# Performance work log

Hardware: AMD Instinct MI355X
Metric: run time of the kernel (lower is better)

## Reference

```python
"""Hybrid decoder trunk: 4 interleaved layers alternating two causal token mixers.

Layer i uses mixer (i mod 2): even layers = widened short gated convolution mixer (LFM2 style),
odd layers = widened dilated sliding-window attention (LongNet mixture of dilations) with QK-norm
and a T5 relative-position bias table shared by all attention layers. Each layer is a single
pre-RMSNorm residual sub-layer whose branch carries a Mamba-style SiLU gate path.

Inputs:  x (BATCH, SEQ, D_MODEL) float32 plus per-layer weights (see setup_inputs).
Output:  (BATCH, SEQ, D_MODEL) residual stream after DEPTH layers.
"""
import math
import jax, jax.numpy as jnp
from jax import lax

D_MODEL = 1024
BATCH = 4
SEQ = 4096
DEPTH = 4

N_MIXERS = 2
CONV_EXPAND = 2
CONV_WIDTH = D_MODEL * CONV_EXPAND
CONV_K = 3
HEAD_DIM = 64
HEADS_PER_GROUP = D_MODEL // HEAD_DIM
DILATED_GROUPS = ((128, 1), (512, 4), (2048, 16))
N_GROUPS = len(DILATED_GROUPS)
ATTN_WIDTH = HEADS_PER_GROUP * HEAD_DIM
QKV_COLS = N_GROUPS * 3 * ATTN_WIDTH
BLOCK = 128
N_BUCKETS = 32
MAX_DISTANCE = 2048
EPS = 1e-6
N_CONV_LAYERS = (DEPTH + 1) // 2
N_ATTN_LAYERS = DEPTH // 2


def rms_norm(x, g):
    xf = x.astype(jnp.float32)
    y = xf * lax.rsqrt(jnp.mean(xf * xf, axis=-1, keepdims=True) + EPS)
    return (y * g.astype(jnp.float32)).astype(x.dtype)


def t5_bucket(dist):
    """Causal T5 bucket of a non-negative token distance (int32)."""
    max_exact = N_BUCKETS // 2
    d = jnp.maximum(dist, 1).astype(jnp.float32)
    large = max_exact + (jnp.log(d / max_exact) / math.log(MAX_DISTANCE / max_exact)
                         * (N_BUCKETS - max_exact)).astype(jnp.int32)
    large = jnp.minimum(large, N_BUCKETS - 1)
    return jnp.where(dist < max_exact, dist, large)


def short_conv_mixer(h, w_in, w_conv, w_out):
    """y = W_out( silu(z) * B * conv3(C * u) ), causal depthwise width-3 conv.
    h: (B,S,D); w_in: (D, 4*E); w_conv: (K, E); w_out: (E, D)."""
    S = h.shape[1]
    proj = h @ w_in
    b_gate, c_gate, u, z = jnp.split(proj, 4, axis=-1)
    v = c_gate * u
    vp = jnp.pad(v, ((0, 0), (CONV_K - 1, 0), (0, 0)))
    conv = sum(w_conv[k] * vp[:, k:k + S] for k in range(CONV_K))
    y = b_gate * conv * jax.nn.silu(z)
    return y @ w_out


def dilated_group_attention(q, k, v, bias_tab, window, dilation):
    """Causal dilated sliding-window attention for one head group.
    Query t attends to keys t - dilation*j, j = 0..window/dilation, gathered by stride:
    the sequence is split into `dilation` residue classes, each a dense sub-sequence on which
    the pattern is a causal local window, evaluated with banded 128-query blocks.
    q,k,v: (B,S,H,Dh); bias_tab: (N_BUCKETS, H).
    Returns out (B,S,H,Dh) and log softmax denominator lse (B,S,H) in float32."""
    B, S, H, Dh = q.shape
    L = S // dilation
    nb = -(-L // BLOCK)
    Lp = nb * BLOCK
    span = window // dilation

    def to_sub(t):
        t = t.reshape(B, L, dilation, H, Dh).transpose(0, 2, 3, 1, 4)
        t = jnp.pad(t, ((0, 0), (0, 0), (0, 0), (0, Lp - L), (0, 0)))
        return t.reshape(B, dilation, H, nb, BLOCK, Dh)

    def band(t):
        prev = jnp.pad(t, ((0, 0), (0, 0), (0, 0), (1, 0), (0, 0), (0, 0)))[:, :, :, :-1]
        return jnp.concatenate([prev, t], axis=4)

    qs = to_sub(q)
    kb = band(to_sub(k))
    vb = band(to_sub(v))
    logits = jnp.einsum('brhnqd,brhnkd->brhnqk', qs, kb).astype(jnp.float32) * (HEAD_DIM ** -0.5)

    a = jnp.arange(BLOCK)[:, None]
    kk = jnp.arange(2 * BLOCK)[None, :]
    step = BLOCK + a - kk
    blk = jnp.arange(nb)[:, None, None]
    key_pos = (blk - 1) * BLOCK + kk[None]
    valid = (step >= 0) & (step <= span) & (key_pos >= 0)
    bucket = t5_bucket(jnp.clip(step, 0, span) * dilation)
    bias = bias_tab.astype(jnp.float32)[bucket].transpose(2, 0, 1)[:, None]

    logits = jnp.where(valid, logits + bias, -jnp.inf)
    lse = jax.nn.logsumexp(logits, axis=-1)
    probs = jnp.exp(logits - lse[..., None])
    out = jnp.einsum('brhnqk,brhnkd->brhnqd', probs.astype(v.dtype), vb)

    out = out.reshape(B, dilation, H, Lp, Dh)[:, :, :, :L]
    out = out.transpose(0, 3, 1, 2, 4).reshape(B, S, H, Dh)
    lse = lse.reshape(B, dilation, H, Lp)[:, :, :, :L]
    lse = lse.transpose(0, 3, 1, 2).reshape(B, S, H)
    return out, lse


def dilated_attention_mixer(h, w_in, q_gain, k_gain, w_out, rel_bias):
    """Single combined projection -> 3 dilation groups (q,k,v each) + SiLU gate path.
    Group outputs of the same head slot are merged weighted by their softmax denominators.
    h: (B,S,D); w_in: (D, QKV_COLS + ATTN_WIDTH); q_gain/k_gain: (G, Dh);
    w_out: (ATTN_WIDTH, D); rel_bias: (N_BUCKETS, G*H)."""
    B, S, _ = h.shape
    proj = h @ w_in
    qkv = proj[..., :QKV_COLS].reshape(B, S, N_GROUPS, 3, HEADS_PER_GROUP, HEAD_DIM)
    z = proj[..., QKV_COLS:]
    outs, lses = [], []
    for g, (window, dilation) in enumerate(DILATED_GROUPS):
        q = rms_norm(qkv[:, :, g, 0], q_gain[g])
        k = rms_norm(qkv[:, :, g, 1], k_gain[g])
        bias_g = rel_bias[:, g * HEADS_PER_GROUP:(g + 1) * HEADS_PER_GROUP]
        o, l = dilated_group_attention(q, k, qkv[:, :, g, 2], bias_g, window, dilation)
        outs.append(o)
        lses.append(l)
    alpha = jax.nn.softmax(jnp.stack(lses, axis=0), axis=0)
    o = jnp.sum(alpha[..., None] * jnp.stack(outs, axis=0).astype(jnp.float32), axis=0)
    y = o.reshape(B, S, ATTN_WIDTH).astype(h.dtype) * jax.nn.silu(z)
    return y @ w_out


def setup_inputs(seed: int = 0) -> dict:
    key = jax.random.key(seed)
    ks = jax.random.split(key, 12)
    f32 = jnp.float32
    nc, na = N_CONV_LAYERS, N_ATTN_LAYERS
    x = jax.random.normal(ks[0], (BATCH, SEQ, D_MODEL), f32)
    conv_norm = 1.0 + 0.1 * jax.random.normal(ks[1], (nc, D_MODEL), f32)
    conv_w_in = jax.random.normal(ks[2], (nc, D_MODEL, 4 * CONV_WIDTH), f32) * D_MODEL ** -0.5
    conv_w = jax.random.normal(ks[3], (nc, CONV_K, CONV_WIDTH), f32) * CONV_K ** -0.5
    conv_w_out = jax.random.normal(ks[4], (nc, CONV_WIDTH, D_MODEL), f32) * CONV_WIDTH ** -0.5
    attn_norm = 1.0 + 0.1 * jax.random.normal(ks[5], (na, D_MODEL), f32)
    attn_w_in = jax.random.normal(ks[6], (na, D_MODEL, QKV_COLS + ATTN_WIDTH), f32) * D_MODEL ** -0.5
    attn_q_gain = 1.0 + 0.1 * jax.random.normal(ks[7], (na, N_GROUPS, HEAD_DIM), f32)
    attn_k_gain = 1.0 + 0.1 * jax.random.normal(ks[8], (na, N_GROUPS, HEAD_DIM), f32)
    attn_w_out = jax.random.normal(ks[9], (na, ATTN_WIDTH, D_MODEL), f32) * ATTN_WIDTH ** -0.5
    rel_bias = 0.5 * jax.random.normal(ks[10], (N_BUCKETS, N_GROUPS * HEADS_PER_GROUP), f32)
    return {"x": x, "conv_norm": conv_norm, "conv_w_in": conv_w_in, "conv_w": conv_w,
            "conv_w_out": conv_w_out, "attn_norm": attn_norm, "attn_w_in": attn_w_in,
            "attn_q_gain": attn_q_gain, "attn_k_gain": attn_k_gain, "attn_w_out": attn_w_out,
            "rel_bias": rel_bias}


def reference(x, conv_norm, conv_w_in, conv_w, conv_w_out, attn_norm, attn_w_in,
              attn_q_gain, attn_k_gain, attn_w_out, rel_bias):
    for i in range(DEPTH):
        j = i // N_MIXERS
        if i % N_MIXERS == 0:
            h = rms_norm(x, conv_norm[j])
            x = x + short_conv_mixer(h, conv_w_in[j], conv_w[j], conv_w_out[j])
        else:
            h = rms_norm(x, attn_norm[j])
            x = x + dilated_attention_mixer(h, attn_w_in[j], attn_q_gain[j], attn_k_gain[j],
                                            attn_w_out[j], rel_bias)
    return x
```

## Files before the change

kernel.hip:

```cpp
#include <hip/hip_runtime.h>
#include <cstdio>
#include <cstdint>
#include <cmath>
namespace pg8 {
#define PG8_LAS __attribute__((address_space(3)))
typedef unsigned short bf16_t;
typedef short bf16x8 __attribute__((ext_vector_type(8)));
typedef float f32x4 __attribute__((ext_vector_type(4)));
typedef unsigned u32x4 __attribute__((ext_vector_type(4)));
constexpr int BM = 256, BK = 64, HALF = 128, HTB = HALF * BK * 2  , STAGE_BYTES = 8 * HTB, NXCD = 8, WGM = 8;

__host__ __device__ __forceinline__ int lds_byte(int r, int c) { const int st = (r >> 4) * 2 + (c >> 5), rr = r & 15, cc = c & 31, ob = rr * 64 + cc * 2; return st * 1024 + (ob ^ (((ob >> 9) & 1) << 5)); }
__host__ __device__ __forceinline__ void stage_rc(int b, int& R, int& C) { const int st = b / 1024, sb = b % 1024, swz = sb ^ (((sb >> 9) & 1) << 5); R = (st >> 1) * 16 + swz / 64; C = (st & 1) * 32 + (swz % 64) / 2; }
__host__ __device__ __forceinline__ int perm32(int rho) { const int n = rho >> 4, i = rho & 15; return 8 * (i >> 2) + 4 * n + (i & 3); }

struct Unit { int pm, pn; };
struct Gemm { const bf16_t* A; const bf16_t* Bt; int M, N, K; };

struct StaticOrder {
    int nM, nN, nwg, G, c;
    __host__ __device__ void init(int M, int N, int G_, int c_) { nM = M / BM; nN = N / BM; nwg = nM * nN; G = G_; c = c_; }
    __host__ __device__ bool next(int i, Unit& u) const {
        const long L = (long)i * G + c; if (L >= nwg) return false;
        int wgid = (int)L; { const int q = nwg / NXCD, r = nwg % NXCD, xcd = wgid % NXCD, off = wgid / NXCD; wgid = (xcd < r ? xcd * (q + 1) : r * (q + 1) + (xcd - r) * q) + off; }
        const int nig = WGM * nN, gid = wgid / nig, fm = gid * WGM, gsz = (nM - fm) < WGM ? (nM - fm) : WGM;
        u.pm = fm + ((wgid % nig) % gsz); u.pn = (wgid % nig) / gsz; return true;
    }
    __device__ __forceinline__ void a_ready(const Unit&) const {}
    __device__ __forceinline__ void done(const Unit&) const {}
};

__device__ __forceinline__ unsigned cvt_pk_bf16(float lo, float hi) { unsigned r; asm volatile("v_cvt_pk_bf16_f32 %0, %1, %2" : "=v"(r) : "v"(lo), "v"(hi)); return r; }
typedef float f32x2 __attribute__((ext_vector_type(2)));

template <class Epi, class Sched, bool ALIGN_EPI = false, bool SP2 = false>
__device__ __forceinline__ void gemm_phase(PG8_LAS unsigned char* lds, const Gemm g, const Sched& S, const Epi& E) {
    const int tid = threadIdx.x, wid = __builtin_amdgcn_readfirstlane(tid >> 6), lane = tid & 63, wr = wid >> 2, wc = wid & 3, fr = lane & 15, fq = lane >> 4;
    const int K = g.K, nt = K / BK;
    unsigned voffA[2], voffB[2];
#pragma unroll
    for (int i = 0; i < 2; ++i) { int R, C; stage_rc(tid * 16 + i * 8192, R, C); const int Rb = Epi::PERM ? ((R & ~31) + perm32(R & 31)) : R;
        voffA[i] = (unsigned)(R * K + C) * 2u; voffB[i] = (unsigned)(Rb * K + C) * 2u; }
    const size_t kstep = (size_t)(BK * 2);
    const size_t hstep = (size_t)HALF * K * 2;
    const size_t tstep = 2 * hstep;
    const unsigned ldsw = (unsigned)wid * 1024u;
    const int aoff = lds_byte(wr * 64 + fr, fq * 8), boff = lds_byte(wc * 32 + fr, fq * 8);
#define PG8_SA(b, h) (((b) * 2 + (h)) * HTB)
#define PG8_SB(b, h) ((4 + (b) * 2 + (h)) * HTB)
#define PG8_STAGE(bufoff, gbase, voff) do { _Pragma("unroll") for (int _i = 0; _i < 2; ++_i) \
        __builtin_amdgcn_global_load_lds((const unsigned*)((const char*)(gbase) + (voff)[_i]), (PG8_LAS unsigned*)(lds + (bufoff) + ldsw + _i * 8192), 16, 0, 0); } while (0)
#define PG8_LDA(dst, b, h) do { _Pragma("unroll") for (int m = 0; m < 4; ++m) _Pragma("unroll") for (int k = 0; k < 2; ++k) dst[m][k] = *(const PG8_LAS bf16x8*)(lds + PG8_SA(b, h) + aoff + m * 2048 + k * 1024); } while (0)
#define PG8_LDB(dst, b, h) do { _Pragma("unroll") for (int n = 0; n < 2; ++n) _Pragma("unroll") for (int k = 0; k < 2; ++k) dst[n][k] = *(const PG8_LAS bf16x8*)(lds + PG8_SB(b, h) + boff + n * 2048 + k * 1024); } while (0)
#define PG8_MMA(ai, bj, At, Bt) do { __builtin_amdgcn_s_setprio(1); _Pragma("unroll") for (int m = 0; m < 4; ++m) _Pragma("unroll") for (int n = 0; n < 2; ++n) _Pragma("unroll") for (int k = 0; k < 2; ++k) \
        acc[ai][bj][m][n] = __builtin_amdgcn_mfma_f32_16x16x32_bf16(Bt[n][k], At[m][k], acc[ai][bj][m][n], 0, 0, 0); __builtin_amdgcn_s_setprio(0); } while (0)
#define PG8_WAIT_V(n) asm volatile("s_waitcnt vmcnt(" #n ")" ::: "memory")
#define PG8_WAIT_L(n) asm volatile("s_waitcnt lgkmcnt(" #n ")" ::: "memory")
#define PG8_BAR __builtin_amdgcn_s_barrier()
#define PG8_SCHED __builtin_amdgcn_sched_barrier(0)
    Unit cur, nxt; int ui = 0;
    if (!S.next(0, cur)) return;
    f32x4 acc[2][2][4][2];
#pragma unroll
    for (int a = 0; a < 2; ++a)
#pragma unroll
        for (int b = 0; b < 2; ++b)
#pragma unroll
            for (int m = 0; m < 4; ++m)
#pragma unroll
                for (int n = 0; n < 2; ++n) acc[a][b][m][n] = (f32x4){0.f, 0.f, 0.f, 0.f};
    bf16x8 At[4][2], B0[2][2], B1[2][2];
    const char* cA = (const char*)g.A + (size_t)cur.pm * tstep; const char* cB = (const char*)g.Bt + (size_t)cur.pn * tstep;
    S.a_ready(cur);
    if constexpr (SP2) {
        PG8_STAGE(PG8_SB(0, 0), cB, voffB); PG8_STAGE(PG8_SB(0, 1), cB + hstep, voffB); PG8_STAGE(PG8_SA(0, 0), cA, voffA); PG8_STAGE(PG8_SA(0, 1), cA + hstep, voffA);
        E.begin(lds, S, tid);
        if (wr == 1) PG8_BAR;
        PG8_WAIT_V(2); PG8_BAR;
        PG8_STAGE(PG8_SB(1, 0), cB + kstep, voffB); PG8_STAGE(PG8_SA(1, 0), cA + kstep, voffA); PG8_STAGE(PG8_SB(1, 1), cB + hstep + kstep, voffB);
        PG8_WAIT_V(6); PG8_BAR;
    } else {
        PG8_STAGE(PG8_SB(0, 0), cB, voffB); PG8_STAGE(PG8_SA(0, 0), cA, voffA); PG8_STAGE(PG8_SB(0, 1), cB + hstep, voffB); PG8_STAGE(PG8_SA(0, 1), cA + hstep, voffA);
        E.begin(lds, S, tid);
        if (wr == 1) PG8_BAR;
        PG8_WAIT_V(4); PG8_BAR;
        PG8_STAGE(PG8_SB(1, 0), cB + kstep, voffB); PG8_STAGE(PG8_SA(1, 0), cA + kstep, voffA); PG8_STAGE(PG8_SB(1, 1), cB + hstep + kstep, voffB);
        PG8_WAIT_V(6); PG8_BAR;
    }
    for (;;) {
        const bool has_next = S.next(ui + 1, nxt);
        const char* nA = has_next ? (const char*)g.A + (size_t)nxt.pm * tstep : cA; const char* nB = has_next ? (const char*)g.Bt + (size_t)nxt.pn * tstep : cB;
        for (int t = 0; t < nt; t += 2) {
            const bool last = (t == nt - 2);
            const char* a1 = cA + (size_t)(t + 1) * kstep;
            const char* a2 = last ? nA : cA + (size_t)(t + 2) * kstep; const char* b2 = last ? nB : cB + (size_t)(t + 2) * kstep;
            const char* a3 = a2 + kstep; const char* b3 = b2 + kstep;
            if (last && has_next) S.a_ready(nxt);
            if constexpr (SP2) {
            PG8_LDB(B0, 0, 0); PG8_LDB(B1, 0, 1); PG8_SCHED; PG8_LDA(At, 0, 0); PG8_STAGE(PG8_SA(1, 1), a1 + hstep, voffA);
            PG8_WAIT_V(8); PG8_WAIT_L(0); PG8_BAR; PG8_MMA(0, 0, At, B0); PG8_MMA(0, 1, At, B1); PG8_BAR; PG8_SCHED;
            PG8_LDA(At, 0, 1); PG8_STAGE(PG8_SB(0, 0), b2, voffB); PG8_STAGE(PG8_SB(0, 1), b2 + hstep, voffB); PG8_STAGE(PG8_SA(0, 0), a2, voffA);
            PG8_WAIT_V(8); PG8_WAIT_L(0); PG8_BAR; PG8_MMA(1, 0, At, B0); PG8_MMA(1, 1, At, B1); PG8_BAR; PG8_SCHED;
            PG8_LDB(B0, 1, 0); PG8_LDB(B1, 1, 1); PG8_SCHED; PG8_LDA(At, 1, 0); PG8_STAGE(PG8_SA(0, 1), a2 + hstep, voffA);
            PG8_WAIT_V(8); PG8_WAIT_L(0); PG8_BAR; PG8_MMA(0, 0, At, B0); PG8_MMA(0, 1, At, B1); PG8_BAR; PG8_SCHED;
            PG8_LDA(At, 1, 1); PG8_STAGE(PG8_SB(1, 0), b3, voffB); PG8_STAGE(PG8_SB(1, 1), b3 + hstep, voffB); PG8_STAGE(PG8_SA(1, 0), a3, voffA);
            PG8_WAIT_V(8); PG8_WAIT_L(0); PG8_BAR; PG8_MMA(1, 0, At, B0); PG8_MMA(1, 1, At, B1); PG8_BAR; PG8_SCHED;
            } else {
            PG8_LDB(B0, 0, 0); PG8_SCHED; PG8_LDA(At, 0, 0); PG8_STAGE(PG8_SA(1, 1), a1 + hstep, voffA);
            PG8_WAIT_L(8); PG8_BAR; PG8_WAIT_L(0); PG8_MMA(0, 0, At, B0); PG8_BAR; PG8_SCHED;
            PG8_LDB(B1, 0, 1); PG8_STAGE(PG8_SB(0, 0), b2, voffB);
            PG8_BAR; PG8_WAIT_L(0); PG8_MMA(0, 1, At, B1); PG8_BAR;
            PG8_LDA(At, 0, 1); PG8_STAGE(PG8_SA(0, 0), a2, voffA);
            PG8_BAR; PG8_WAIT_L(0); PG8_MMA(1, 0, At, B0); PG8_BAR; PG8_SCHED;
            PG8_STAGE(PG8_SB(0, 1), b2 + hstep, voffB);
            PG8_WAIT_V(6); PG8_BAR; PG8_MMA(1, 1, At, B1); PG8_BAR;
            PG8_LDB(B0, 1, 0); PG8_SCHED; PG8_LDA(At, 1, 0); PG8_STAGE(PG8_SA(0, 1), a2 + hstep, voffA);
            PG8_WAIT_L(8); PG8_BAR; PG8_WAIT_L(0); PG8_MMA(0, 0, At, B0); PG8_BAR; PG8_SCHED;
            PG8_LDB(B1, 1, 1); PG8_STAGE(PG8_SB(1, 0), b3, voffB);
            PG8_BAR; PG8_WAIT_L(0); PG8_MMA(0, 1, At, B1); PG8_BAR;
            PG8_LDA(At, 1, 1); PG8_STAGE(PG8_SA(1, 0), a3, voffA);
            PG8_BAR; PG8_WAIT_L(0); PG8_MMA(1, 0, At, B0); PG8_BAR; PG8_SCHED;
            PG8_STAGE(PG8_SB(1, 1), b3 + hstep, voffB);
            PG8_WAIT_V(6); PG8_BAR; PG8_MMA(1, 1, At, B1); PG8_BAR;
            }
        }
        if constexpr (ALIGN_EPI) { if (wr == 0) PG8_BAR; }
        if constexpr (!Epi::AFTER_DRAIN) { E(acc, cur, wr, wc, fr, fq, ui); S.done(cur); }
        if (!has_next) break;
#pragma unroll
        for (int a = 0; a < 2; ++a)
#pragma unroll
            for (int b = 0; b < 2; ++b)
#pragma unroll
                for (int m = 0; m < 4; ++m)
#pragma unroll
                    for (int n = 0; n < 2; ++n) acc[a][b][m][n] = (f32x4){0.f, 0.f, 0.f, 0.f};
        cur = nxt; cA = nA; cB = nB; ++ui;
        if constexpr (ALIGN_EPI) { if (wr == 1) PG8_BAR; }
    }
    PG8_WAIT_V(0);
    if constexpr (!ALIGN_EPI) { if (wr == 0) PG8_BAR; }
    PG8_BAR;
    if constexpr (Epi::AFTER_DRAIN) { E.fused(acc, cur, wr, wc, fr, fq, lds, wid, lane); S.done(cur); }
#undef PG8_SA
#undef PG8_SB
#undef PG8_STAGE
#undef PG8_LDA
#undef PG8_LDB
#undef PG8_MMA
#undef PG8_WAIT_V
#undef PG8_WAIT_L
#undef PG8_BAR
#undef PG8_SCHED
}
}

constexpr int BATCH = 4, SEQ = 4096, DM = 1024, MROWS = BATCH * SEQ;
constexpr int CE = 2048, CN = 4 * CE;
constexpr int NH = 16, HD = 64, NG = 3, QKVC = 9216, AN = 10240;
constexpr float EPS = 1e-6f, LOG2E = 1.4426950408889634f, QSCALE = 0.125f * LOG2E;
constexpr int NPHASE = 18;

constexpr size_t MiB = 1u << 20;
constexpr size_t WS_CTL = 0, CTL_ZERO_BYTES = 1 * MiB;
constexpr size_t WS_SSQ = 1 * MiB;
constexpr size_t WS_W1 = 2 * MiB, WS_W2 = 18 * MiB, WS_W3 = 22 * MiB, WS_W4 = 42 * MiB;
constexpr size_t WS_LSE = 44 * MiB;
constexpr size_t WS_BIAS = 47 * MiB;
constexpr size_t WS_XB = 48 * MiB;
constexpr size_t WS_QO = 80 * MiB;
constexpr size_t WS_CG = 112 * MiB;
constexpr size_t WS_KA = 176 * MiB, WS_VA = 208 * MiB, WS_KB = 240 * MiB, WS_VB = 272 * MiB;
constexpr size_t WS_Y = WS_KA;
constexpr size_t WS_SIDE = 304 * MiB;
constexpr size_t WS_END = 307 * MiB;
constexpr int CW_TMO = 0, CW_BAR = 4096;

#define GAS __attribute__((address_space(1)))
#define LAS __attribute__((address_space(3)))
typedef unsigned short bf16;
typedef unsigned v4u __attribute__((ext_vector_type(4)));
typedef unsigned v2u __attribute__((ext_vector_type(2)));
typedef float f32x4 __attribute__((ext_vector_type(4)));
typedef short bf16x8 __attribute__((ext_vector_type(8)));
typedef GAS unsigned gu32;
#define RLX_AGENT __ATOMIC_RELAXED, __HIP_MEMORY_SCOPE_AGENT
#define LDS_WAIT() asm volatile("s_waitcnt lgkmcnt(0)" ::: "memory")
#define VM_WAIT() asm volatile("s_waitcnt vmcnt(0)" ::: "memory")
__device__ __forceinline__ unsigned f2bf(float f) { unsigned u = __builtin_bit_cast(unsigned, f); return (u + 0x7fffu + ((u >> 16) & 1u)) >> 16; }
typedef float f32x2_t __attribute__((ext_vector_type(2))); typedef __bf16 bf16x2_t __attribute__((ext_vector_type(2)));
__device__ __forceinline__ unsigned pk2(float lo, float hi) { f32x2_t v = {lo, hi}; bf16x2_t b = __builtin_convertvector(v, bf16x2_t); return __builtin_bit_cast(unsigned, b); }
__device__ __forceinline__ float bf2f(unsigned h) { return __builtin_bit_cast(float, h << 16); }
__device__ __forceinline__ float bflo(unsigned w) { return __builtin_bit_cast(float, w << 16); }
__device__ __forceinline__ float bfhi(unsigned w) { return __builtin_bit_cast(float, w & 0xffff0000u); }
__device__ __forceinline__ float sigmoidf_(float z) { return __builtin_amdgcn_rcpf(1.0f + __builtin_amdgcn_exp2f(-z * LOG2E)); }
__device__ __forceinline__ float row_rs(const float* ssq, int row) {
    const f32x4* p = (const f32x4*)(ssq + (size_t)row * 16);
    const f32x4 s = (p[0] + p[1]) + (p[2] + p[3]);
    return 1.0f / sqrtf(((s.x + s.y) + (s.z + s.w)) * (1.0f / DM) + EPS);
}
__device__ __forceinline__ float wave_sum(float v) {
#pragma unroll
    for (int o = 1; o < 64; o <<= 1) v += __shfl_xor(v, o);
    return v;
}
__device__ __forceinline__ int t5_bucket(int d) {
    if (d < 16) return d;
    int b = 15;
    b += (d >= 16); b += (d >= 22); b += (d >= 30); b += (d >= 40); b += (d >= 54); b += (d >= 73); b += (d >= 99); b += (d >= 134);
    b += (d >= 182); b += (d >= 246); b += (d >= 332); b += (d >= 450); b += (d >= 609); b += (d >= 825); b += (d >= 1117); b += (d >= 1513);
    return b;
}

#define XB_TMO      128
#define XB_XCNT(j)  (256  + 64 * (j))
#define XB_XSUB(j)  (1280 + 64 * (j))
#define XB_XGEN(j)  (2304 + 64 * (j))
#define XB_TOP      3328
#define XB_TOPGEN   3392
#define XCD_BAR_WORDS 3456
#define XB_SPIN_CAP (1u << 18)

__device__ __forceinline__ unsigned xb_ld(unsigned* p)              { return __hip_atomic_load(p, __ATOMIC_RELAXED, __HIP_MEMORY_SCOPE_AGENT); }
__device__ __forceinline__ unsigned xb_add(unsigned* p, unsigned v) { return __hip_atomic_fetch_add(p, v, __ATOMIC_RELAXED, __HIP_MEMORY_SCOPE_AGENT); }
__device__ __forceinline__ unsigned xb_xcc_id() { return (unsigned)__builtin_amdgcn_s_getreg((3 << 11) | 20) & 0xFu; }
#define XB_SPIN(cond, bar) do { unsigned _sp = 0; while (cond) { __builtin_amdgcn_s_sleep(1); \
    if ((++_sp & 255u) == 0u) { if (xb_ld(&(bar)[XB_TMO])) break; if (_sp > XB_SPIN_CAP) { atomicAdd(&(bar)[XB_TMO], 1u); break; } } } } while (0)

struct XcdBarrier {
    unsigned* bar; unsigned x;
    volatile LAS unsigned* st;
};

__device__ __forceinline__ XcdBarrier xcd_barrier_post(unsigned* bar, volatile LAS unsigned* st) {
    XcdBarrier b; b.bar = bar; b.x = xb_xcc_id(); b.st = st;
    if (threadIdx.x == 0) (void)xb_add(&bar[XB_XCNT(b.x)], 1u);
    return b;
}
__device__ __forceinline__ void xcd_barrier_complete(unsigned* bar, unsigned x, unsigned& nloc, unsigned& nx) {
    const unsigned G = gridDim.x * gridDim.y * gridDim.z;
    unsigned sum, cnt, mine, sp = 0u;
    for (;;) {
        sum = 0u; cnt = 0u; mine = 0u;
#pragma unroll
        for (unsigned j = 0; j < 16; ++j) { const unsigned c = xb_ld(&bar[XB_XCNT(j)]); sum += c; cnt += (c > 0u) ? 1u : 0u; mine = (j == x) ? c : mine; }
        if (sum == G) break;
        __builtin_amdgcn_s_sleep(1);
        if ((++sp & 255u) == 0u) { if (xb_ld(&bar[XB_TMO])) break; if (sp > XB_SPIN_CAP) { atomicAdd(&bar[XB_TMO], 1u); break; } }
    }
    nloc = mine > 0u ? mine : 1u; nx = cnt > 0u ? cnt : 1u;
}

__device__ __forceinline__ void xcd_barrier(const XcdBarrier& b) {
    asm volatile("s_waitcnt vmcnt(0)" ::: "memory");
    __syncthreads();
    if (threadIdx.x == 0) {
        unsigned* bar = b.bar;
        __builtin_amdgcn_s_waitcnt(0);
        unsigned nloc = b.st[0], nx = b.st[1];
        if (nloc == 0u) { xcd_barrier_complete(bar, b.x, nloc, nx); b.st[0] = nloc; b.st[1] = nx; }
        const unsigned old = xb_add(&bar[XB_XSUB(b.x)], 1u);
        const unsigned gen = old / nloc;
        if (old + 1u == (gen + 1u) * nloc) {
            __builtin_amdgcn_fence(__ATOMIC_RELEASE, "agent");
            asm volatile("s_waitcnt vmcnt(0)" ::: "memory");
            const unsigned og = xb_add(&bar[XB_TOP], 1u);
            const unsigned tg = og / nx;
            if (og + 1u == (tg + 1u) * nx) xb_add(&bar[XB_TOPGEN], 1u);
            else XB_SPIN(xb_ld(&bar[XB_TOPGEN]) == tg, bar);
            __builtin_amdgcn_fence(__ATOMIC_ACQUIRE, "agent");
            xb_add(&bar[XB_XGEN(b.x)], 1u);
            asm volatile("s_waitcnt vmcnt(0)" ::: "memory");
        } else {
            XB_SPIN(xb_ld(&bar[XB_XGEN(b.x)]) == gen, bar);
            __builtin_amdgcn_fence(__ATOMIC_ACQUIRE, "agent");
            asm volatile("s_waitcnt vmcnt(0)" ::: "memory");
        }
    }
    __syncthreads();
}

#ifndef DUP_EPI
#define DUP_EPI 0
#endif
namespace epi {
using pg8::Unit; using pg8::bf16_t;

__device__ __forceinline__ void rows_rs(const float* ssq, int row0  , int fq, float (&rs)[2][4]) {
    f32x4 pp[2][4];
#pragma unroll
    for (int ai = 0; ai < 2; ++ai)
#pragma unroll
        for (int m = 0; m < 4; ++m) pp[ai][m] = *(const f32x4*)(ssq + (size_t)(row0 + ai * 128 + m * 16) * 16 + 4 * fq);
#pragma unroll
    for (int ai = 0; ai < 2; ++ai)
#pragma unroll
        for (int m = 0; m < 4; ++m) { float t = (pp[ai][m][0] + pp[ai][m][1]) + (pp[ai][m][2] + pp[ai][m][3]); t += __shfl_xor(t, 16); t += __shfl_xor(t, 32); rs[ai][m] = __builtin_amdgcn_rsqf(t * (1.0f / DM) + EPS); }
}
struct ConvIn {
    static constexpr bool PERM = false, AFTER_DRAIN = false, DUP = (DUP_EPI != 0);
    const float* ssq; bf16_t* V; bf16_t* G;
    template <class Sched> __device__ __forceinline__ void begin(LAS unsigned char*, const Sched&, int) const {}
    __device__ __forceinline__ void operator()(const f32x4 (&acc)[2][2][4][2], const Unit& u, int wr, int wc, int fr, int fq, int) const {
        const int ch0 = u.pn * 64 + wc * 16 + 4 * fq;
        float rsv[2][4]; rows_rs(ssq, u.pm * 256 + wr * 64 + fr, fq, rsv);
#pragma unroll
        for (int ai = 0; ai < 2; ++ai)
#pragma unroll
            for (int m = 0; m < 4; ++m) {
                const int row = u.pm * 256 + ai * 128 + wr * 64 + m * 16 + fr;
                const float rs = rsv[ai][m];
                const f32x4 b = acc[ai][0][m][0] * rs, c = acc[ai][0][m][1] * rs, uu = acc[ai][1][m][0] * rs, z = acc[ai][1][m][1] * rs;
                const f32x4 v = c * uu;
                f32x4 g;
#pragma unroll
                for (int i = 0; i < 4; ++i) g[i] = b[i] * z[i] * sigmoidf_(z[i]);
                v2u wv, wg; wv.x = pk2(v[0], v[1]); wv.y = pk2(v[2], v[3]); wg.x = pk2(g[0], g[1]); wg.y = pk2(g[2], g[3]);
                *(v2u*)(V + (size_t)row * CE + ch0) = wv;
                *(v2u*)(G + (size_t)row * CE + ch0) = wg;
            }
    }
};


constexpr int RSTAB_OFF = 152832, GTAB_OFF = 161024;
template <class Sched> __device__ __forceinline__ void fill_rstab(LAS unsigned char* lds, const float* ssq, const Sched& S, int tid) {
    LAS float* tab = (LAS float*)(lds + RSTAB_OFF);
    Unit u;
    for (int i = tid >> 8; i < 8 && S.next(i, u); i += 2) {
        const f32x4* p = (const f32x4*)(ssq + (size_t)(u.pm * 256 + (tid & 255)) * 16);
        const f32x4 s = (p[0] + p[1]) + (p[2] + p[3]);
        tab[i * 256 + (tid & 255)] = __builtin_amdgcn_rsqf(((s[0] + s[1]) + (s[2] + s[3])) * (1.0f / DM) + EPS);
    }
}
__device__ __forceinline__ void tab_rs(LAS unsigned char* lds, int ui, int wr, int fr, float (&rs)[2][4]) {
    const LAS float* tab = (const LAS float*)(lds + RSTAB_OFF) + ui * 256 + wr * 64 + fr;
#pragma unroll
    for (int ai = 0; ai < 2; ++ai)
#pragma unroll
        for (int m = 0; m < 4; ++m) rs[ai][m] = tab[ai * 128 + m * 16];
}
struct ConvFused {
    static constexpr bool PERM = false, AFTER_DRAIN = false, DUP = false;
    const float* ssq; bf16_t* Y; const float* cw; float* side; LAS unsigned char* xch;
    static __device__ __forceinline__ f32x4 unpk(v2u p) { return (f32x4){bflo(p.x), bfhi(p.x), bflo(p.y), bfhi(p.y)}; }
    template <class Sched> __device__ __forceinline__ void begin(LAS unsigned char* lds, const Sched& S, int tid) const { fill_rstab(lds, ssq, S, tid); }
    __device__ __forceinline__ void operator()(const f32x4 (&acc)[2][2][4][2], const Unit& u, int wr, int wc, int fr, int fq, int ui) const {
        const int ch0 = u.pn * 64 + wc * 16 + 4 * fq;
        float rsv[2][4]; tab_rs(xch - 131072, ui, wr, fr, rsv);
        const f32x4 w0 = *(const f32x4*)(cw + ch0), w1 = *(const f32x4*)(cw + CE + ch0), w2 = *(const f32x4*)(cw + 2 * CE + ch0);
        v2u vq[2][4]; f32x4 gt[2][4];
#pragma unroll
        for (int ai = 0; ai < 2; ++ai)
#pragma unroll
            for (int m = 0; m < 4; ++m) {
                const float rs = rsv[ai][m];
                const f32x4 b = acc[ai][0][m][0] * rs, c = acc[ai][0][m][1] * rs, uu = acc[ai][1][m][0] * rs, z = acc[ai][1][m][1] * rs;
                const f32x4 v = c * uu;
                vq[ai][m].x = pk2(v[0], v[1]); vq[ai][m].y = pk2(v[2], v[3]);
#pragma unroll
                for (int i = 0; i < 4; ++i) gt[ai][m][i] = b[i] * z[i] * sigmoidf_(z[i]);
            }
        LAS unsigned char* my = xch + (wr * 4 + wc) * 2720 + fq * 8;
        LAS unsigned char* other = xch + ((1 - wr) * 4 + wc) * 2720 + fq * 8;
        const bool seq_start = (u.pm & 15) == 0;
        if (fr >= 14) {
            const int hr = fr - 14;
            *(LAS v2u*)(other + ((wr == 0 ? 0 : 66) + hr) * 40) = vq[0][3];
            if (wr == 0) *(LAS v2u*)(other + (66 + hr) * 40) = vq[1][3];
            else *(f32x4*)(side + ((size_t)u.pm * 6 + 4 + hr) * CE + ch0) = unpk(vq[1][3]);
        }
        if (wr == 0 && fr < 2) *(LAS v2u*)(my + fr * 40) = (v2u){0u, 0u};
#pragma unroll
        for (int m = 0; m < 4; ++m) *(LAS v2u*)(my + (2 + 16 * m + fr) * 40) = vq[0][m];
        asm volatile("s_waitcnt lgkmcnt(0)\n\ts_barrier" ::: "memory");
#pragma unroll
        for (int ai = 0; ai < 2; ++ai) {
            if (ai == 1) {
#pragma unroll
                for (int m = 0; m < 4; ++m) *(LAS v2u*)(my + (2 + 16 * m + fr) * 40) = vq[1][m];
                asm volatile("s_waitcnt lgkmcnt(0)" ::: "memory");
            }
#pragma unroll
            for (int m = 0; m < 4; ++m) {
                const int k = 16 * m + fr;
                int r1 = k + 1, r2 = k;
                if (ai == 1) { if (k < 1) r1 = 67; if (k < 2) r2 = 66 + k; }
                const f32x4 p1 = unpk(*(const LAS v2u*)(my + r1 * 40)), p2 = unpk(*(const LAS v2u*)(my + r2 * 40)), v = unpk(vq[ai][m]);
#ifdef DBG_NOPREV
                const f32x4 cv = w2 * v + (w1 * p1 + w0 * p2) * 0.0f;
#else
                const f32x4 cv = w2 * v + w1 * p1 + w0 * p2;
#endif
#ifdef DBG_Y0
                const f32x4 y = gt[ai][m] * cv * 0.0f;
#else
                const f32x4 y = gt[ai][m] * cv;
#endif
                const int row = u.pm * 256 + ai * 128 + wr * 64 + k;
                v2u wy; wy.x = pk2(y[0], y[1]); wy.y = pk2(y[2], y[3]);
                *(v2u*)(Y + (size_t)row * CE + ch0) = wy;
                if (ai == 0 && m == 0 && wr == 0 && fr < 2 && !seq_start) {
                    *(f32x4*)(side + ((size_t)u.pm * 6 + fr) * CE + ch0) = gt[0][0];
                    *(f32x4*)(side + ((size_t)u.pm * 6 + 2 + fr) * CE + ch0) = cv;
                }
            }
        }
    }
};
struct Resid {
    static constexpr bool PERM = false, AFTER_DRAIN = false, DUP = false;
    const float* xin; float* xout; bf16_t* xb; float* ssq;
    template <class Sched> __device__ __forceinline__ void begin(LAS unsigned char*, const Sched&, int) const {}
    __device__ __forceinline__ void operator()(const f32x4 (&acc)[2][2][4][2], const Unit& u, int wr, int wc, int fr, int fq, int) const {
        const int col0 = u.pn * 256 + wc * 32 + 4 * fq;
        const size_t off0 = (size_t)(u.pm * 256 + wr * 64 + fr) * DM + col0;
        f32x4 pre[4][2][2];
#pragma unroll
        for (int i = 0; i < 4; ++i)
#pragma unroll
            for (int bj = 0; bj < 2; ++bj)
#pragma unroll
                for (int n = 0; n < 2; ++n) pre[i][bj][n] = *(const f32x4*)(xin + off0 + (size_t)(16 * i) * DM + bj * 128 + n * 16);
#pragma unroll
        for (int i = 0; i < 8; ++i) {
            const int ai = i >> 2, m = i & 3;
            const size_t off = off0 + (size_t)(ai * 128 + m * 16) * DM;
            float ss = 0.f; f32x4 xn[2][2];
#pragma unroll
            for (int bj = 0; bj < 2; ++bj)
#pragma unroll
                for (int n = 0; n < 2; ++n) { xn[bj][n] = pre[i & 3][bj][n] + acc[ai][bj][m][n]; const f32x4 t = xn[bj][n]; ss += (t[0] * t[0] + t[1] * t[1]) + (t[2] * t[2] + t[3] * t[3]); }
            if (i < 4) {
#pragma unroll
                for (int bj = 0; bj < 2; ++bj)
#pragma unroll
                    for (int n = 0; n < 2; ++n) pre[i & 3][bj][n] = *(const f32x4*)(xin + off + (size_t)128 * DM + bj * 128 + n * 16);
            }
#pragma unroll
            for (int bj = 0; bj < 2; ++bj)
#pragma unroll
                for (int n = 0; n < 2; ++n) {
                    *(f32x4*)(xout + off + bj * 128 + n * 16) = xn[bj][n];
                    v2u w; w.x = pk2(xn[bj][n][0], xn[bj][n][1]); w.y = pk2(xn[bj][n][2], xn[bj][n][3]);
                    *(v2u*)(xb + off + bj * 128 + n * 16) = w;
                }
            ss += __shfl_xor(ss, 16); ss += __shfl_xor(ss, 32);
            if (fq == 0) ssq[(size_t)(u.pm * 256 + ai * 128 + wr * 64 + m * 16 + fr) * 16 + u.pn * 4 + wc] = ss;
        }
    }
};
template <int MODE> struct ResidB {
    static constexpr bool PERM = false, AFTER_DRAIN = false, DUP = false;
    const float* xin; float* xout; bf16_t* xb; float* ssq; bf16_t* xbw;
    template <class Sched> __device__ __forceinline__ void begin(LAS unsigned char*, const Sched&, int) const {}
    __device__ __forceinline__ void operator()(const f32x4 (&acc)[2][2][4][2], const Unit& u, int wr, int wc, int fr, int fq, int) const {
        const int col0 = u.pn * 256 + wc * 32 + 4 * fq;
        const size_t off0 = (size_t)(u.pm * 256 + wr * 64 + fr) * DM + col0;
        if constexpr (MODE == 0) {
            f32x4 pre[4][2][2];
#pragma unroll
            for (int i = 0; i < 4; ++i)
#pragma unroll
                for (int bj = 0; bj < 2; ++bj)
#pragma unroll
                    for (int n = 0; n < 2; ++n) pre[i][bj][n] = *(const f32x4*)(xin + off0 + (size_t)(16 * i) * DM + bj * 128 + n * 16);
#pragma unroll
            for (int i = 0; i < 8; ++i) {
                const int ai = i >> 2, m = i & 3;
                const size_t off = off0 + (size_t)(ai * 128 + m * 16) * DM;
                float ss = 0.f; f32x4 xn[2][2];
#pragma unroll
                for (int bj = 0; bj < 2; ++bj)
#pragma unroll
                    for (int n = 0; n < 2; ++n) { xn[bj][n] = pre[i & 3][bj][n] + acc[ai][bj][m][n]; const f32x4 t = xn[bj][n]; ss += (t[0] * t[0] + t[1] * t[1]) + (t[2] * t[2] + t[3] * t[3]); }
                if (i < 4) {
#pragma unroll
                    for (int bj = 0; bj < 2; ++bj)
#pragma unroll
                        for (int n = 0; n < 2; ++n) pre[i & 3][bj][n] = *(const f32x4*)(xin + off + (size_t)128 * DM + bj * 128 + n * 16);
                }
#pragma unroll
                for (int bj = 0; bj < 2; ++bj)
#pragma unroll
                    for (int n = 0; n < 2; ++n) { v2u w; w.x = pk2(xn[bj][n][0], xn[bj][n][1]); w.y = pk2(xn[bj][n][2], xn[bj][n][3]); *(v2u*)(xbw + off + bj * 128 + n * 16) = w; }
                ss += __shfl_xor(ss, 16); ss += __shfl_xor(ss, 32);
                if (fq == 0) ssq[(size_t)(u.pm * 256 + ai * 128 + wr * 64 + m * 16 + fr) * 16 + u.pn * 4 + wc] = ss;
            }
        } else {
            v2u pre[8][2][2];
#pragma unroll
            for (int i = 0; i < 8; ++i)
#pragma unroll
                for (int bj = 0; bj < 2; ++bj)
#pragma unroll
                    for (int n = 0; n < 2; ++n) pre[i][bj][n] = *(const v2u*)(xb + off0 + (size_t)((i >> 2) * 128 + (i & 3) * 16) * DM + bj * 128 + n * 16);
#pragma unroll
            for (int i = 0; i < 8; ++i) {
                const int ai = i >> 2, m = i & 3;
                const size_t off = off0 + (size_t)(ai * 128 + m * 16) * DM;
                float ss = 0.f;
#pragma unroll
                for (int bj = 0; bj < 2; ++bj)
#pragma unroll
                    for (int n = 0; n < 2; ++n) {
                        const v2u p = pre[i][bj][n];
                        const f32x4 t = (f32x4){bflo(p.x), bfhi(p.x), bflo(p.y), bfhi(p.y)} + acc[ai][bj][m][n];
                        if constexpr (MODE == 2) { *(f32x4*)(xout + off + bj * 128 + n * 16) = t; }
                        else { ss += (t[0] * t[0] + t[1] * t[1]) + (t[2] * t[2] + t[3] * t[3]); v2u w; w.x = pk2(t[0], t[1]); w.y = pk2(t[2], t[3]); *(v2u*)(xbw + off + bj * 128 + n * 16) = w; }
                    }
                if constexpr (MODE != 2) {
                    ss += __shfl_xor(ss, 16); ss += __shfl_xor(ss, 32);
                    if (fq == 0) ssq[(size_t)(u.pm * 256 + ai * 128 + wr * 64 + m * 16 + fr) * 16 + u.pn * 4 + wc] = ss;
                }
            }
        }
    }
};
struct QKV {
    static constexpr bool PERM = true, AFTER_DRAIN = false, DUP = (DUP_EPI != 0);
    const float* ssq; bf16_t* Q; bf16_t* K; bf16_t* Vv; const float* qg; const float* kg; LAS unsigned char* lds0;
    template <class Sched> __device__ __forceinline__ void begin(LAS unsigned char* lds, const Sched& S, int tid) const {
        fill_rstab(lds, ssq, S, tid);
        if (tid < 128) ((LAS float*)(lds + GTAB_OFF))[tid] = tid < 64 ? qg[tid] * QSCALE : kg[tid - 64];
    }
    __device__ __forceinline__ void operator()(const f32x4 (&acc)[2][2][4][2], const Unit& u, int wr, int wc, int fr, int fq, int ui) const {
        const int which = u.pn >> 2, h = (u.pn & 3) * 4 + wc;
        bf16_t* base = Q + (ptrdiff_t)(which == 1) * (K - Q) + (ptrdiff_t)(which == 2) * (Vv - Q);
        const LAS float* gp = (const LAS float*)(lds0 + GTAB_OFF) + (which == 1 ? 64 : 0); const float gsc = 1.0f; const bool nrm = which < 2;
        const f32x4 g00 = *(const LAS f32x4*)(gp + 8 * fq), g01 = *(const LAS f32x4*)(gp + 8 * fq + 4), g10 = *(const LAS f32x4*)(gp + 32 + 8 * fq), g11 = *(const LAS f32x4*)(gp + 32 + 8 * fq + 4);
        float rsv[2][4]; tab_rs(lds0, ui, wr, fr, rsv);
#pragma unroll
        for (int ai = 0; ai < 2; ++ai)
#pragma unroll
            for (int m = 0; m < 4; ++m) {
                const int row = u.pm * 256 + ai * 128 + wr * 64 + m * 16 + fr;
                const float rs = rsv[ai][m];
                f32x4 v[2][2]; float ss = 0.f;
#pragma unroll
                for (int bj = 0; bj < 2; ++bj)
#pragma unroll
                    for (int n = 0; n < 2; ++n) { v[bj][n] = acc[ai][bj][m][n] * rs; const f32x4 t = v[bj][n]; ss += (t[0] * t[0] + t[1] * t[1]) + (t[2] * t[2] + t[3] * t[3]); }
                ss += __shfl_xor(ss, 16); ss += __shfl_xor(ss, 32);
                const float rn = gsc * __builtin_amdgcn_rsqf(ss * (1.0f / HD) + EPS);
#pragma unroll
                for (int bj = 0; bj < 2; ++bj) {
                    f32x4 a = v[bj][0], b = v[bj][1];
                    if (nrm) { a = a * (bj == 0 ? g00 : g10) * rn; b = b * (bj == 0 ? g01 : g11) * rn; }
                    v4u w; w.x = pk2(a[0], a[1]); w.y = pk2(a[2], a[3]); w.z = pk2(b[0], b[1]); w.w = pk2(b[2], b[3]);
                    *(v4u*)(base + (size_t)row * DM + h * HD + 32 * bj + 8 * fq) = w;
                }
            }
    }
};
struct ZMerge {
    static constexpr bool PERM = true, AFTER_DRAIN = false, DUP = false;
    const float* ssq; const bf16_t* O0; const bf16_t* O1; const bf16_t* O2; const float* lse; bf16_t* Y; LAS unsigned char* lds0;
    struct RowIn { v4u a[2], b[2], c[2]; float l0, l1, l2; };
    __device__ __forceinline__ void load_row(RowIn& r, int row, int h, int fq) const {
        const size_t off = (size_t)row * DM + h * HD + 8 * fq;
        r.l0 = lse[((size_t)0 * MROWS + row) * 16 + h]; r.l1 = lse[((size_t)1 * MROWS + row) * 16 + h]; r.l2 = lse[((size_t)2 * MROWS + row) * 16 + h];
#pragma unroll
        for (int bj = 0; bj < 2; ++bj) { r.a[bj] = *(const v4u*)(O0 + off + 32 * bj); r.b[bj] = *(const v4u*)(O1 + off + 32 * bj); r.c[bj] = *(const v4u*)(O2 + off + 32 * bj); }
    }
    template <class Sched> __device__ __forceinline__ void begin(LAS unsigned char* lds, const Sched& S, int tid) const { fill_rstab(lds, ssq, S, tid); }
    __device__ __forceinline__ void operator()(const f32x4 (&acc)[2][2][4][2], const Unit& u, int wr, int wc, int fr, int fq, int ui) const {
        const int h = u.pn * 4 + wc, row0 = u.pm * 256 + wr * 64 + fr;
        RowIn in[2];
        load_row(in[0], row0, h, fq);
        float rsv[2][4]; tab_rs(lds0, ui, wr, fr, rsv);
#pragma unroll
        for (int i = 0; i < 8; ++i) {
            const int ai = i >> 2, m = i & 3, row = row0 + ai * 128 + m * 16;
            if (i + 1 < 8) load_row(in[(i + 1) & 1], row0 + ((i + 1) >> 2) * 128 + ((i + 1) & 3) * 16, h, fq);
            const RowIn& r = in[i & 1];
            const float rs = rsv[ai][m];
            const float mx = fmaxf(r.l0, fmaxf(r.l1, r.l2));
            float w0 = __builtin_amdgcn_exp2f(r.l0 - mx), w1 = __builtin_amdgcn_exp2f(r.l1 - mx), w2 = __builtin_amdgcn_exp2f(r.l2 - mx);
            const float inv = __builtin_amdgcn_rcpf(w0 + w1 + w2); w0 *= inv; w1 *= inv; w2 *= inv;
#pragma unroll
            for (int bj = 0; bj < 2; ++bj) {
                const v4u a = r.a[bj], b = r.b[bj], c = r.c[bj];
                float o[8];
#pragma unroll
                for (int k = 0; k < 4; ++k) { o[2 * k] = w0 * bflo(a[k]) + w1 * bflo(b[k]) + w2 * bflo(c[k]); o[2 * k + 1] = w0 * bfhi(a[k]) + w1 * bfhi(b[k]) + w2 * bfhi(c[k]); }
                const f32x4 z0 = acc[ai][bj][m][0] * rs, z1 = acc[ai][bj][m][1] * rs;
                float y[8];
#pragma unroll
                for (int k = 0; k < 4; ++k) { y[k] = o[k] * z0[k] * sigmoidf_(z0[k]); y[4 + k] = o[4 + k] * z1[k] * sigmoidf_(z1[k]); }
                v4u w; w.x = pk2(y[0], y[1]); w.y = pk2(y[2], y[3]); w.z = pk2(y[4], y[5]); w.w = pk2(y[6], y[7]);
                *(v4u*)(Y + (size_t)row * DM + h * HD + 32 * bj + 8 * fq) = w;
            }
        }
    }
};
}

template <int MODE> __device__ __forceinline__ int wt_dest_row(int n) {
    if (MODE == 1) { const int type = n >> 11, e = n & 2047, pn = e >> 6, el = e & 63; return 256 * pn + 128 * (type >> 1) + 32 * (el >> 4) + 16 * (type & 1) + (el & 15); }
    if (MODE == 3) { const int blk = n >> 10, r = n & 1023, h = r >> 6, d = r & 63; return blk * 1024 + 256 * (h >> 2) + 128 * (d >> 5) + 32 * (h & 3) + (d & 31); }
    return n;
}
template <int MODE> __device__ __forceinline__ void p0_transpose_item(const float* W, int K, int N, const float* scale, bf16* WT, LAS float* scr  , int item, int lane) {
    const int nblk = N / 64, kb = item / nblk, nb = item % nblk, k0 = 64 * kb, n0 = 64 * nb;
    const int kr = lane >> 4, c4 = lane & 15;
    f32x4 v[16];
#pragma unroll
    for (int i = 0; i < 16; ++i) v[i] = *(const GAS f32x4*)(W + (size_t)(k0 + 4 * i + kr) * N + n0 + 4 * c4);
#pragma unroll
    for (int i = 0; i < 16; ++i) { const float s = scale ? scale[k0 + 4 * i + kr] : 1.0f; LAS float* d = scr + (4 * i + kr) * 65 + 4 * c4;
        d[0] = v[i][0] * s; d[1] = v[i][1] * s; d[2] = v[i][2] * s; d[3] = v[i][3] * s; }
    LDS_WAIT(); asm volatile("" ::: "memory");
    const int c = lane & 7, nl = lane >> 3;
#pragma unroll
    for (int j = 0; j < 8; ++j) { const int n = nl + 8 * j; const LAS float* s = scr + (8 * c) * 65 + n;
        v4u o; o.x = pk2(s[0 * 65], s[1 * 65]); o.y = pk2(s[2 * 65], s[3 * 65]); o.z = pk2(s[4 * 65], s[5 * 65]); o.w = pk2(s[6 * 65], s[7 * 65]);
        *(GAS v4u*)(WT + (size_t)wt_dest_row<MODE>(n0 + n) * K + k0 + 8 * c) = o; }
    LDS_WAIT(); asm volatile("" ::: "memory");
}
struct Ptrs {
    const float *x, *conv_norm, *conv_w_in, *conv_w, *conv_w_out, *attn_norm, *attn_w_in, *q_gain, *k_gain, *attn_w_out, *rel_bias;
    float* out; unsigned char* ws;
};
__device__ __forceinline__ void p0_weights(const Ptrs& P, int j, LAS unsigned char* lds, int vcu, int G, int wave, int lane) {
    LAS float* scr = (LAS float*)(lds + wave * 16640);
    const int gw = vcu * 8 + wave, NGW = G * 8;
    bf16* W1 = (bf16*)(P.ws + WS_W1); bf16* W2 = (bf16*)(P.ws + WS_W2); bf16* W3 = (bf16*)(P.ws + WS_W3); bf16* W4 = (bf16*)(P.ws + WS_W4);
    constexpr int I1 = (DM / 64) * (CN / 64), I2 = (CE / 64) * (DM / 64), I3 = (DM / 64) * (AN / 64), I4 = (DM / 64) * (DM / 64), IL = I1 + I2 + I3 + I4;
    for (int it = gw; it < IL; it += NGW) {
        int r = it;
        if (r < I1) { p0_transpose_item<1>(P.conv_w_in + (size_t)j * DM * CN, DM, CN, P.conv_norm + j * DM, W1, scr, r, lane); continue; } r -= I1;
        if (r < I2) { p0_transpose_item<0>(P.conv_w_out + (size_t)j * CE * DM, CE, DM, nullptr, W2, scr, r, lane); continue; } r -= I2;
        if (r < I3) { p0_transpose_item<3>(P.attn_w_in + (size_t)j * DM * AN, DM, AN, P.attn_norm + j * DM, W3, scr, r, lane); continue; } r -= I3;
        p0_transpose_item<0>(P.attn_w_out + (size_t)j * DM * DM, DM, DM, nullptr, W4, scr, r, lane);
    }
}
__device__ __forceinline__ void p0_prologue(const Ptrs& P, LAS unsigned char* lds, int vcu, int G, int wave, int lane, int tid) {
    p0_weights(P, 0, lds, vcu, G, wave, lane);
    const int gw = vcu * 8 + wave, NGW = G * 8;
    bf16* XB = (bf16*)(P.ws + WS_XB); float* SSQ = (float*)(P.ws + WS_SSQ);
    for (int m = 2 * gw; m < MROWS; m += 2 * NGW) {
        const GAS f32x4* xr = (const GAS f32x4*)(P.x + (size_t)m * DM) + lane;
        GAS v2u* o8 = (GAS v2u*)(XB + (size_t)m * DM) + lane;
        f32x4 v[8];
#pragma unroll
        for (int jj = 0; jj < 8; ++jj) v[jj] = xr[64 * jj];
        float s0 = 0.f, s1 = 0.f;
#pragma unroll
        for (int jj = 0; jj < 8; ++jj) { const f32x4 t = v[jj]; const float q = (t.x * t.x + t.y * t.y) + (t.z * t.z + t.w * t.w); if (jj < 4) s0 += q; else s1 += q;
            v2u w; w.x = pk2(t.x, t.y); w.y = pk2(t.z, t.w); o8[64 * jj] = w; }
        s0 = wave_sum(s0); s1 = wave_sum(s1);
        if (lane < 32) SSQ[(size_t)m * 16 + lane] = lane == 0 ? s0 : (lane == 16 ? s1 : 0.f);
    }
    float* BT = (float*)(P.ws + WS_BIAS);
    for (int i = vcu * 512 + tid; i < NG * NH * 132; i += G * 512) {
        const int g = i / (NH * 132), r = i % (NH * 132), h = r / 132, st = r % 132;
        const int dil = g == 0 ? 1 : (g == 1 ? 4 : 16);
        BT[i] = st <= 128 ? P.rel_bias[t5_bucket(st * dil) * (NG * NH) + g * NH + h] * LOG2E : 0.f;
    }
}
__device__ __forceinline__ void conv_fixup(bf16* Y, const float* side, const float* cw, int pm, int tid) {
    if ((pm & 15) == 0) return;
    const int ch = 4 * tid;
    const f32x4 g0 = *(const f32x4*)(side + ((size_t)pm * 6 + 0) * CE + ch), g1 = *(const f32x4*)(side + ((size_t)pm * 6 + 1) * CE + ch);
    const f32x4 c0 = *(const f32x4*)(side + ((size_t)pm * 6 + 2) * CE + ch), c1 = *(const f32x4*)(side + ((size_t)pm * 6 + 3) * CE + ch);
    const f32x4 va = *(const f32x4*)(side + ((size_t)(pm - 1) * 6 + 4) * CE + ch), vb = *(const f32x4*)(side + ((size_t)(pm - 1) * 6 + 5) * CE + ch);
    const f32x4 w0 = *(const f32x4*)(cw + ch), w1 = *(const f32x4*)(cw + CE + ch);
    const f32x4 y0 = g0 * (c0 + w1 * vb + w0 * va), y1 = g1 * (c1 + w0 * vb);
    v2u a, b; a.x = pk2(y0[0], y0[1]); a.y = pk2(y0[2], y0[3]); b.x = pk2(y1[0], y1[1]); b.y = pk2(y1[2], y1[3]);
    *(v2u*)(Y + (size_t)(pm * 256) * CE + ch) = a; *(v2u*)(Y + (size_t)(pm * 256 + 1) * CE + ch) = b;
}

namespace attn {
typedef float f32x16 __attribute__((ext_vector_type(16)));
typedef short s16x4 __attribute__((ext_vector_type(4)));
typedef short v4i16_t __attribute__((ext_vector_type(4)));
constexpr int L_K = 0, L_V = 49152, L_B = 98304, L_O = 118784, L_END = 151552, L_WS = 161536 + 256;
static_assert(L_O + 8 * 4096 == L_END && L_B + 5 * 4096 == L_O, "attention LDS map");
__device__ __forceinline__ int crow(int r, int hi) { return (r & 3) + 8 * (r >> 2) + 4 * hi; }
__device__ __forceinline__ s16x4 vtr(LAS const unsigned char* p) { return __builtin_bit_cast(s16x4, __builtin_amdgcn_ds_read_tr16_b64_v4i16((LAS v4i16_t*)p)); }
__device__ __forceinline__ float swapmax(float m) { auto rr = __builtin_amdgcn_permlane32_swap(__float_as_uint(m), __float_as_uint(m), false, false); return fmaxf(__uint_as_float(rr[0]), __uint_as_float(rr[1])); }
__device__ __forceinline__ float swapsum(float m) { auto rr = __builtin_amdgcn_permlane32_swap(__float_as_uint(m), __float_as_uint(m), false, false); return __uint_as_float(rr[0]) + __uint_as_float(rr[1]); }

#define ATT_BAR() asm volatile("s_waitcnt lgkmcnt(0)\n\ts_barrier" ::: "memory")
__device__ __forceinline__ void glds16(const void* gsrc, unsigned lds_dst) { unsigned keep;
    asm volatile("s_mov_b32 %0, m0\n\ts_mov_b32 m0, %2\n\ts_nop 0\n\tglobal_load_lds_dwordx4 %1, off\n\ts_mov_b32 m0, %0" : "=&s"(keep) : "v"(gsrc), "s"(lds_dst) : "memory"); }
template <int DIL> struct Job {
    int bh, c, n0, h; size_t rowb;
    __device__ __forceinline__ void decode(int id) { constexpr int CPC = (SEQ / DIL) / 256; bh = id >> 4; const int sub = id & 15; c = sub / CPC; n0 = (sub % CPC) * 256; h = bh & 15; rowb = (size_t)(bh >> 4) * SEQ; }
};
template <int DIL, bool ISV> __device__ __forceinline__ void issue_kv(LAS unsigned char* lds, const bf16* src, const Job<DIL>& J, int w, int lane) {
#pragma unroll
    for (int i = 0; i < 6; ++i) {
        const int kb = w * 6 + i, row = kb * 8 + (lane >> 3), pc = lane & 7;
        int pos = J.n0 - 128 + row; pos = pos < 0 ? 0 : pos;
        const size_t ro = (J.rowb + (size_t)pos * DIL + J.c) * DM + J.h * HD;
        const int sw = ISV ? ((((pc >> 2) ^ ((row >> 1) & 1)) * 32) + (pc & 3) * 8) : ((pc ^ ((row >> 1) & 7)) * 8);
        glds16(src + ro + sw, (unsigned)__builtin_amdgcn_readfirstlane((int)((unsigned)(uintptr_t)lds + (ISV ? L_V : L_K) + kb * 1024)));
    }
}
__device__ __forceinline__ void ld16_asm(bf16x8& dst, const bf16* p) { asm volatile("global_load_dwordx4 %0, %1, off" : "=v"(dst) : "v"(p) : "memory"); }

template <int DIL> __device__ __forceinline__ void phase(LAS unsigned char* lds, const bf16* QO, bf16* OUT, const bf16* Kg, const bf16* Vg, const float* biasT  , float* lse  , int vcu, int G) {
    const int tid = threadIdx.x, lane = tid & 63, r32 = lane & 31, hi = lane >> 5;
    const int w = __builtin_amdgcn_readfirstlane(tid >> 6);
    constexpr int NJS = BATCH * NH * 16;
    int id = vcu * 4;
    if (id >= NJS) return;
    Job<DIL> J; J.decode(id);
    bf16x8 q0, q1, q2, q3;
    issue_kv<DIL, false>(lds, Kg, J, w, lane);
    { const bf16* qp = QO + (J.rowb + (size_t)(J.n0 + 32 * w + r32) * DIL + J.c) * DM + J.h * HD + hi * 8; ld16_asm(q0, qp); ld16_asm(q1, qp + 16); ld16_asm(q2, qp + 32); ld16_asm(q3, qp + 48); }
    issue_kv<DIL, true>(lds, Vg, J, w, lane);
    int cur_bh = -1; bool first = true;
    for (;;) {
        const int nid = id + (((id & 3) == 3) ? (G * 4 - 3) : 1);
        const bool has_next = nid < NJS;
        Job<DIL> JN; JN.decode(has_next ? nid : id);
        if (J.bh != cur_bh) {
            cur_bh = J.bh;
#pragma unroll
            for (int i = 0; i < 10; ++i) {
                const int e = tid + 512 * i, j = e >> 10, rem = e & 1023, rg = rem >> 8, ln = (rem & 255) >> 2, i4 = rem & 3;
                const int r = 4 * rg + i4, a = ln & 31, hh = ln >> 5, kk = 32 * j + crow(r, hh), step = 128 + a - kk;
                float val = -INFINITY;
                if (step >= 0 && step <= 128) val = biasT[J.h * 132 + step];
                ((LAS float*)(lds + L_B))[e] = val;
            }
        }
        if (first) { first = false; asm volatile("s_waitcnt vmcnt(6)" : "+v"(q0), "+v"(q1), "+v"(q2), "+v"(q3) :: "memory"); }
        ATT_BAR();
        const int n0 = J.n0, h = J.h, c = J.c; const size_t rowb = J.rowb;
        const size_t qrow = rowb + (size_t)(n0 + 32 * w + r32) * DIL + c;
        const int jstart = (n0 == 0 && w < 4) ? 4 - w : 0;
        f32x16 S[5];
#pragma unroll
        for (int j = 0; j < 5; ++j) {
            if (j < jstart) {
#pragma unroll
                for (int r = 0; r < 16; ++r) S[j][r] = -INFINITY;
            } else {
                f32x16 cinit;
#pragma unroll
                for (int rg = 0; rg < 4; ++rg) { const f32x4 t = *(const LAS f32x4*)(lds + L_B + j * 4096 + rg * 1024 + lane * 16); cinit[4 * rg] = t[0]; cinit[4 * rg + 1] = t[1]; cinit[4 * rg + 2] = t[2]; cinit[4 * rg + 3] = t[3]; }
#pragma unroll
                for (int d0 = 0; d0 < 4; ++d0) {
                    const bf16x8 kf = *(const LAS bf16x8*)(lds + L_K + (32 * w + 32 * j + r32) * 128 + (((2 * d0 + hi) ^ ((r32 >> 1) & 7)) * 16));
                    cinit = __builtin_amdgcn_mfma_f32_32x32x16_bf16(kf, d0 == 0 ? q0 : (d0 == 1 ? q1 : (d0 == 2 ? q2 : q3)), cinit, 0, 0, 0);
                }
                S[j] = cinit;
            }
        }
        ATT_BAR();
        bf16x8 n0q, n1q, n2q, n3q;
        if (has_next) {
            issue_kv<DIL, false>(lds, Kg, JN, w, lane);
            const bf16* qp = QO + (JN.rowb + (size_t)(JN.n0 + 32 * w + r32) * DIL + JN.c) * DM + JN.h * HD + hi * 8; ld16_asm(n0q, qp); ld16_asm(n1q, qp + 16); ld16_asm(n2q, qp + 32); ld16_asm(n3q, qp + 48);
        }
        float m = -INFINITY;
#pragma unroll
        for (int j = 0; j < 5; ++j)
#pragma unroll
            for (int r = 0; r < 16; ++r) m = fmaxf(m, S[j][r]);
        m = swapmax(m);
        float lsum = 0.f;
#pragma unroll
        for (int j = 0; j < 5; ++j)
#pragma unroll
            for (int r = 0; r < 16; ++r) { const float p = __builtin_amdgcn_exp2f(S[j][r] - m); S[j][r] = p; lsum += p; }
        lsum = swapsum(lsum);
        if (has_next) asm volatile("s_waitcnt vmcnt(10)" ::: "memory"); else asm volatile("s_waitcnt vmcnt(0)" ::: "memory");
        ATT_BAR();
        f32x16 o[2];
#pragma unroll
        for (int r = 0; r < 16; ++r) { o[0][r] = 0.f; o[1][r] = 0.f; }
        const int vq = (lane & 15) >> 2, vx = (vq >> 1) & 1;
        const LAS unsigned char* vrow = lds + L_V + (32 * w + 4 * hi + vq) * 128 + ((lane >> 4) & 1) * 32 + (lane & 3) * 8;
        const LAS unsigned char* vbh[2] = {vrow + vx * 64, vrow + (1 - vx) * 64};
#pragma unroll
        for (int j = 0; j < 5; ++j)
#pragma unroll
            for (int s = 0; s < 2; ++s) {
                v4u pw; pw.x = pk2(S[j][8 * s], S[j][8 * s + 1]); pw.y = pk2(S[j][8 * s + 2], S[j][8 * s + 3]); pw.z = pk2(S[j][8 * s + 4], S[j][8 * s + 5]); pw.w = pk2(S[j][8 * s + 6], S[j][8 * s + 7]);
                const bf16x8 pa = __builtin_bit_cast(bf16x8, pw);
#pragma unroll
                for (int d0 = 0; d0 < 2; ++d0) {
                    const s16x4 lo = vtr(vbh[d0] + (32 * j + 16 * s) * 128), hh = vtr(vbh[d0] + (32 * j + 16 * s + 8) * 128);
                    const bf16x8 vf = (bf16x8){lo[0], lo[1], lo[2], lo[3], hh[0], hh[1], hh[2], hh[3]};
                    o[d0] = __builtin_amdgcn_mfma_f32_32x32x16_bf16(pa, vf, o[d0], 0, 0, 0);
                }
            }
        ATT_BAR();
        if (has_next) issue_kv<DIL, true>(lds, Vg, JN, w, lane);
        LAS float* wsf = (LAS float*)(lds + L_WS) + w * 64;
        if (hi == 0) { wsf[r32] = lsum; lse[qrow * 16 + h] = m + log2f(lsum); }
        asm volatile("s_waitcnt lgkmcnt(0)" ::: "memory");
        float rli[16];
#pragma unroll
        for (int r = 0; r < 16; ++r) rli[r] = __builtin_amdgcn_rcpf(wsf[crow(r, hi)]);
        LAS bf16* stg = (LAS bf16*)(lds + L_O) + w * 2048;
#pragma unroll
        for (int r = 0; r < 16; ++r) { const int orow = crow(r, hi);
#pragma unroll
            for (int d0 = 0; d0 < 2; ++d0) stg[orow * 64 + d0 * 32 + r32] = (bf16)(pk2(o[d0][r] * rli[r], 0.f) & 0xffffu); }
        asm volatile("s_waitcnt lgkmcnt(0)" ::: "memory");
#pragma unroll
        for (int i = 0; i < 4; ++i) { const int row = i * 8 + (lane >> 3), ch = lane & 7; const v4u v = *(const LAS v4u*)(stg + row * 64 + ch * 8);
            *(v4u*)(OUT + (rowb + (size_t)(n0 + 32 * w + row) * DIL + c) * DM + h * HD + ch * 8) = v; }
        if (!has_next) break;
        asm volatile("s_waitcnt vmcnt(6)" : "+v"(n0q), "+v"(n1q), "+v"(n2q), "+v"(n3q) :: "memory");
        id = nid; J = JN; q0 = n0q; q1 = n1q; q2 = n2q; q3 = n3q;
    }
    asm volatile("s_waitcnt vmcnt(0) lgkmcnt(0)\n\ts_barrier" ::: "memory");
}
#undef ATT_BAR
}

#ifndef PARITY_SPLIT
#define PARITY_SPLIT 1
#endif
#ifndef GEMM_SP2
#define GEMM_SP2 true
#endif
#ifndef GEMM_ALIGN
#define GEMM_ALIGN true
#endif
#ifndef DUP_RES
#define DUP_RES 0
#endif
#ifndef DUP_BAR
#define DUP_BAR 0
#endif
constexpr int LDS_BYTES = 163840;
constexpr int XCH_OFF = 131072;
constexpr int MISC_OFF = 161536;
struct Args { const float* in[11]; float* out; unsigned char* ws; int ph_lo, ph_hi; };

enum PhaseKind { PK_P0A, PK_P0B, PK_C1, PK_C3, PK_A1, PK_A1A2, PK_A2, PK_A3, PK_A4 };
struct PhaseDesc { int kind, j, g; };
__host__ __device__ constexpr PhaseDesc phase_desc(int ph) {
    if (ph == 0) return {PK_P0A, 0, 0};
    if (ph == 9) return {PK_P0B, 1, 0};
    const int j = ph >= 10 ? 1 : 0, s = ph - (j ? 10 : 1);
    switch (s) {
        case 0: return {PK_C1, j, 0};
        case 1: return {PK_C3, j, 0};
        case 2: return {PK_A1, j, 0};
        case 3: return {PK_A1A2, j, 0};
        case 4: return {PK_A1A2, j, 1};
        case 5: return {PK_A2, j, 2};
        case 6: return {PK_A3, j, 0};
        default: return {PK_A4, j, 0};
    }
}
__device__ __forceinline__ size_t kbuf_off(int g) { return g == 1 ? WS_KB : WS_KA; }
__device__ __forceinline__ size_t vbuf_off(int g) { return g == 1 ? WS_VB : WS_VA; }

template <int J, int G1> __device__ __forceinline__ void run_qkv_gemm(const Args& args, LAS unsigned char* lds, int G, int bx) {
    unsigned char* ws = args.ws;
    bf16* XB = (bf16*)(ws + WS_XB); float* SSQ = (float*)(ws + WS_SSQ);
    bf16* QO = (bf16*)(ws + WS_QO) + (size_t)G1 * MROWS * DM;
    pg8::Gemm gm{XB, (const bf16*)(ws + WS_W3) + (size_t)G1 * 3072 * DM, MROWS, 3072, DM}; pg8::StaticOrder S; S.init(MROWS, 3072, G, bx);
    epi::QKV E{SSQ, QO, (bf16*)(ws + kbuf_off(G1)), (bf16*)(ws + vbuf_off(G1)), args.in[7] + (J * NG + G1) * HD, args.in[8] + (J * NG + G1) * HD, lds};
    pg8::gemm_phase<epi::QKV, pg8::StaticOrder, GEMM_ALIGN, GEMM_SP2>(lds, gm, S, E);
}
template <int G0> __device__ __forceinline__ void run_attn(const Args& args, LAS unsigned char* lds, int vcu, int G) {
    unsigned char* ws = args.ws;
    constexpr int dil = G0 == 0 ? 1 : (G0 == 1 ? 4 : 16);
    bf16* QO = (bf16*)(ws + WS_QO) + (size_t)G0 * MROWS * DM;
    attn::phase<dil>(lds, QO, QO, (const bf16*)(ws + kbuf_off(G0)), (const bf16*)(ws + vbuf_off(G0)), (const float*)(ws + WS_BIAS) + G0 * NH * 132, (float*)(ws + WS_LSE) + (size_t)G0 * MROWS * 16, vcu, G);
}

template <int PH> __device__ __forceinline__ void run_phase(const Args& args, LAS unsigned char* lds) {
    constexpr PhaseDesc D = phase_desc(PH);
    constexpr int j = D.j;
    const int tid = threadIdx.x, lane = tid & 63, wave = __builtin_amdgcn_readfirstlane(tid >> 6);
    const int G = gridDim.x, bx = blockIdx.x, vcu = (G % 8 == 0) ? (bx % 8) * (G / 8) + bx / 8 : bx;
    unsigned char* ws = args.ws;
    float* SSQ = (float*)(ws + WS_SSQ); bf16* XB = (bf16*)(ws + WS_XB);
    (void)lane; (void)wave; (void)SSQ; (void)XB; (void)vcu;
    if constexpr (D.kind == PK_P0A || D.kind == PK_P0B) {
        Ptrs P;
        P.x = args.in[0]; P.conv_norm = args.in[1]; P.conv_w_in = args.in[2]; P.conv_w = args.in[3]; P.conv_w_out = args.in[4]; P.attn_norm = args.in[5];
        P.attn_w_in = args.in[6]; P.q_gain = args.in[7]; P.k_gain = args.in[8]; P.attn_w_out = args.in[9]; P.rel_bias = args.in[10]; P.out = args.out; P.ws = args.ws;
        if constexpr (D.kind == PK_P0A) p0_prologue(P, lds, vcu, G, wave, lane, tid);
        else p0_weights(P, 1, lds, vcu, G, wave, lane);
    } else if constexpr (D.kind == PK_C1) {
        pg8::Gemm g{XB, (const bf16*)(ws + WS_W1), MROWS, CN, DM}; pg8::StaticOrder S; S.init(MROWS, CN, G, bx);
        epi::ConvFused E{SSQ, (bf16*)(ws + WS_CG), args.in[3] + (size_t)j * 3 * CE, (float*)(ws + WS_SIDE), lds + XCH_OFF};
        pg8::gemm_phase<epi::ConvFused, pg8::StaticOrder, true, GEMM_SP2>(lds, g, S, E);
    } else if constexpr (D.kind == PK_C3 || D.kind == PK_A4) {
        constexpr bool C3 = D.kind == PK_C3; constexpr int K = C3 ? CE : DM;
        const bf16* A = (const bf16*)(ws + (C3 ? WS_CG : WS_Y));
        pg8::Gemm g{A, (const bf16*)(ws + (C3 ? WS_W2 : WS_W4)), MROWS, DM, K}; pg8::StaticOrder S; S.init(MROWS, DM, G, bx);
        if constexpr (C3) { pg8::Unit fu; for (int i = 0; S.next(i, fu); ++i) conv_fixup((bf16*)(ws + WS_CG), (const float*)(ws + WS_SIDE), args.in[3] + (size_t)j * 3 * CE, fu.pm, tid);
            asm volatile("s_waitcnt vmcnt(0)" ::: "memory"); __syncthreads(); }
        constexpr int RMODE = (j == 0 && C3) ? 0 : ((j == 1 && !C3) ? 2 : 1);
#if DUP_RES
        if constexpr (RMODE == 1 && (DUP_RES == 1) == C3) { epi::ResidB<RMODE> E2{args.in[0], args.out, XB, SSQ, (bf16*)(ws + WS_VB)}; pg8::gemm_phase<epi::ResidB<RMODE>, pg8::StaticOrder, false, true>(lds, g, S, E2); }
#endif
        epi::ResidB<RMODE> E{args.in[0], args.out, XB, SSQ, XB};
        pg8::gemm_phase<epi::ResidB<RMODE>, pg8::StaticOrder, false, true>(lds, g, S, E);
    } else if constexpr (D.kind == PK_A1) {
        run_qkv_gemm<j, 0>(args, lds, G, bx);
    } else if constexpr (D.kind == PK_A1A2) {
#if PARITY_SPLIT
        const bool attn_first = ((bx >> 3) & 1) != 0;
#else
        const bool attn_first = false;
#endif
        if (attn_first) { run_attn<D.g>(args, lds, vcu, G); run_qkv_gemm<j, D.g + 1>(args, lds, G, bx); }
        else            { run_qkv_gemm<j, D.g + 1>(args, lds, G, bx); run_attn<D.g>(args, lds, vcu, G); }
    } else if constexpr (D.kind == PK_A2) {
        run_attn<D.g>(args, lds, vcu, G);
    } else if constexpr (D.kind == PK_A3) {
        const bf16* O0 = (const bf16*)(ws + WS_QO); const bf16* O1 = O0 + (size_t)MROWS * DM; const bf16* O2 = O1 + (size_t)MROWS * DM;
        pg8::Gemm g{XB, (const bf16*)(ws + WS_W3) + (size_t)QKVC * DM, MROWS, DM, DM}; pg8::StaticOrder S; S.init(MROWS, DM, G, bx);
        epi::ZMerge E{SSQ, O0, O1, O2, (const float*)(ws + WS_LSE), (bf16*)(ws + WS_Y), lds};
        pg8::gemm_phase<epi::ZMerge, pg8::StaticOrder, false, true>(lds, g, S, E);
    }
}

__global__ void __launch_bounds__(512, 2) mk_fwd(Args args) {
    extern __shared__ __attribute__((aligned(16))) unsigned char lds_raw[];
    LAS unsigned char* lds = (LAS unsigned char*)lds_raw;
    volatile LAS unsigned* MISC = (volatile LAS unsigned*)(lds + MISC_OFF);
    for (int u = threadIdx.x; u < (LDS_BYTES - MISC_OFF) / 4; u += 512) ((LAS unsigned*)(lds + MISC_OFF))[u] = 0u;
    __syncthreads();
    gu32* ctl = (gu32*)(args.ws + WS_CTL);
    XcdBarrier bar; bar.bar = (unsigned*)(ctl + CW_BAR); bar.x = 0; bar.st = nullptr;
    const int lo = args.ph_lo, hi = args.ph_hi;
    if (hi - lo > 1) bar = xcd_barrier_post((unsigned*)(ctl + CW_BAR), MISC + 8);
#if DUP_BAR
#define RUN(k) if (lo <= (k) && (k) < hi) { run_phase<(k)>(args, lds); if ((k) + 1 < hi) { xcd_barrier(bar); xcd_barrier(bar); } }
#else
#define RUN(k) if (lo <= (k) && (k) < hi) { run_phase<(k)>(args, lds); if ((k) + 1 < hi) xcd_barrier(bar); }
#endif
    RUN(0) RUN(1) RUN(2) RUN(3) RUN(4) RUN(5) RUN(6) RUN(7) RUN(8) RUN(9) RUN(10) RUN(11) RUN(12) RUN(13) RUN(14) RUN(15) RUN(16) RUN(17)
#undef RUN
}

extern "C" void kernel_launch(void* const* d_in, const int* in_sizes, int n_in, void* d_out, int out_size, void* d_ws, size_t ws_size, hipStream_t stream) {
    static int grid = 0;
    if (grid == 0) {
        if (n_in != 11 || in_sizes[0] != MROWS * DM || out_size != MROWS * DM || ws_size < WS_END) { fprintf(stderr, "kernel_launch: unexpected shapes (n_in %d, ws %zu); nothing launched\n", n_in, ws_size); grid = -1; return; }
        int dev = 0, cus = 0, per_cu = 0;
        if (hipGetDevice(&dev) != hipSuccess || hipDeviceGetAttribute(&cus, hipDeviceAttributeMultiprocessorCount, dev) != hipSuccess) { grid = -1; return; }
        if (hipFuncSetAttribute((const void*)mk_fwd, hipFuncAttributeMaxDynamicSharedMemorySize, LDS_BYTES) != hipSuccess) { fprintf(stderr, "kernel_launch: hipFuncSetAttribute failed\n"); grid = -1; return; }
        if (hipOccupancyMaxActiveBlocksPerMultiprocessor(&per_cu, (const void*)mk_fwd, 512, LDS_BYTES) != hipSuccess || per_cu < 1) { fprintf(stderr, "kernel_launch: occupancy query says %d blocks per CU; nothing launched\n", per_cu); (void)hipGetLastError(); grid = -1; return; }
        grid = cus;
    }
    if (grid < 0) return;
    (void)hipMemsetAsync((char*)d_ws + WS_CTL, 0, CTL_ZERO_BYTES, stream);
    Args a{};
    for (int i = 0; i < 11; ++i) a.in[i] = (const float*)d_in[i];
    a.out = (float*)d_out; a.ws = (unsigned char*)d_ws;
    a.ph_lo = 0; a.ph_hi = NPHASE; hipLaunchKernelGGL(mk_fwd, dim3(grid), dim3(512), LDS_BYTES, stream, a);
}
```

Measured before the change: 1.603 ms.

## Head-major dilated QKV layout, fold weight prep into phases, restructure epilogues

The QKV epilogue now stores Q/K/V in a head-major, dilation-permuted row order so the dilated attention reads contiguous rows, and the merge epilogue reads the attention outputs in that order. The separate weight-preparation phase for layer pair 1 is removed. Its work is split and interleaved with the conv GEMM and first QKV GEMM phases using a parity-based ordering, cutting one grid-wide barrier phase. The ZMerge epilogue precomputes the SiLU gate and prefetches four rows ahead, and the conv epilogue hoists its LDS reads. The attention LDS map is reorganised, the control-area memset is shrunk, the spin-wait sleep is removed, and several compile-time probe switches are added. These changes risk correctness in layout indexing and add register pressure.

```diff
diff --git a/kernel.hip b/kernel.hip
--- a/kernel.hip
+++ b/kernel.hip
@@ -125,7 +125,7 @@
             }
         }
         if constexpr (ALIGN_EPI) { if (wr == 0) PG8_BAR; }
-        if constexpr (!Epi::AFTER_DRAIN) { E(acc, cur, wr, wc, fr, fq, ui); S.done(cur); }
+        if constexpr (!Epi::AFTER_DRAIN) { E(acc, cur, wr, wc, fr, fq, ui); if constexpr (Epi::DUP) { asm volatile("" ::: "memory"); if (E.scratch) { Epi E2 = E; E2.set_probe(); E2(acc, cur, wr, wc, fr, fq, ui); } } S.done(cur); }
         if (!has_next) break;
 #pragma unroll
         for (int a = 0; a < 2; ++a)
@@ -159,10 +159,10 @@
 constexpr int CE = 2048, CN = 4 * CE;
 constexpr int NH = 16, HD = 64, NG = 3, QKVC = 9216, AN = 10240;
 constexpr float EPS = 1e-6f, LOG2E = 1.4426950408889634f, QSCALE = 0.125f * LOG2E;
-constexpr int NPHASE = 18;
+constexpr int NPHASE = 17;
 
 constexpr size_t MiB = 1u << 20;
-constexpr size_t WS_CTL = 0, CTL_ZERO_BYTES = 1 * MiB;
+constexpr size_t WS_CTL = 0, CTL_ZERO_BYTES = 32768;
 constexpr size_t WS_SSQ = 1 * MiB;
 constexpr size_t WS_W1 = 2 * MiB, WS_W2 = 18 * MiB, WS_W3 = 22 * MiB, WS_W4 = 42 * MiB;
 constexpr size_t WS_LSE = 44 * MiB;
@@ -190,6 +190,25 @@
 __device__ __forceinline__ unsigned f2bf(float f) { unsigned u = __builtin_bit_cast(unsigned, f); return (u + 0x7fffu + ((u >> 16) & 1u)) >> 16; }
 typedef float f32x2_t __attribute__((ext_vector_type(2))); typedef __bf16 bf16x2_t __attribute__((ext_vector_type(2)));
 __device__ __forceinline__ unsigned pk2(float lo, float hi) { f32x2_t v = {lo, hi}; bf16x2_t b = __builtin_convertvector(v, bf16x2_t); return __builtin_bit_cast(unsigned, b); }
+#ifndef ST_WT
+#define ST_WT 0
+#endif
+#ifndef ST_NT
+#define ST_NT 0
+#endif
+__device__ __forceinline__ void st16(void* p, v4u v) {
+#if ST_WT
+    asm volatile("global_store_dwordx4 %0, %1, off sc1\n\ts_nop 1" :: "v"(p), "v"(v) : "memory");
+#elif ST_NT
+    __builtin_nontemporal_store(v, (v4u*)p);
+#else
+    *(v4u*)p = v;
+#endif
+}
+__device__ __forceinline__ size_t hm_row(int row  , int h, int sh) {
+    const int b = row >> 12, t = row & 4095, p = ((t & ((1 << sh) - 1)) << (12 - sh)) | (t >> sh);
+    return ((size_t)((b * 16 + h) * 4096 + p)) * 64;
+}
 __device__ __forceinline__ float bf2f(unsigned h) { return __builtin_bit_cast(float, h << 16); }
 __device__ __forceinline__ float bflo(unsigned w) { return __builtin_bit_cast(float, w << 16); }
 __device__ __forceinline__ float bfhi(unsigned w) { return __builtin_bit_cast(float, w & 0xffff0000u); }
@@ -220,11 +239,14 @@
 #define XB_TOPGEN   3392
 #define XCD_BAR_WORDS 3456
 #define XB_SPIN_CAP (1u << 18)
+#ifndef XB_SLEEP
+#define XB_SLEEP 0
+#endif
 
 __device__ __forceinline__ unsigned xb_ld(unsigned* p)              { return __hip_atomic_load(p, __ATOMIC_RELAXED, __HIP_MEMORY_SCOPE_AGENT); }
 __device__ __forceinline__ unsigned xb_add(unsigned* p, unsigned v) { return __hip_atomic_fetch_add(p, v, __ATOMIC_RELAXED, __HIP_MEMORY_SCOPE_AGENT); }
 __device__ __forceinline__ unsigned xb_xcc_id() { return (unsigned)__builtin_amdgcn_s_getreg((3 << 11) | 20) & 0xFu; }
-#define XB_SPIN(cond, bar) do { unsigned _sp = 0; while (cond) { __builtin_amdgcn_s_sleep(1); \
+#define XB_SPIN(cond, bar) do { unsigned _sp = 0; while (cond) { __builtin_amdgcn_s_sleep(XB_SLEEP); \
     if ((++_sp & 255u) == 0u) { if (xb_ld(&(bar)[XB_TMO])) break; if (_sp > XB_SPIN_CAP) { atomicAdd(&(bar)[XB_TMO], 1u); break; } } } } while (0)
 
 struct XcdBarrier {
@@ -280,6 +302,14 @@
     __syncthreads();
 }
 
+#ifndef EP_NT
+#define EP_NT 0
+#endif
+#if EP_NT
+#define EP_LD(p) __builtin_nontemporal_load(p)
+#else
+#define EP_LD(p) (*(p))
+#endif
 #ifndef DUP_EPI
 #define DUP_EPI 0
 #endif
@@ -374,29 +404,24 @@
 #pragma unroll
         for (int m = 0; m < 4; ++m) *(LAS v2u*)(my + (2 + 16 * m + fr) * 40) = vq[0][m];
         asm volatile("s_waitcnt lgkmcnt(0)\n\ts_barrier" ::: "memory");
-#pragma unroll
-        for (int ai = 0; ai < 2; ++ai) {
-            if (ai == 1) {
-#pragma unroll
-                for (int m = 0; m < 4; ++m) *(LAS v2u*)(my + (2 + 16 * m + fr) * 40) = vq[1][m];
-                asm volatile("s_waitcnt lgkmcnt(0)" ::: "memory");
-            }
+        v2u q1[2][4], q2[2][4];
+#pragma unroll
+        for (int m = 0; m < 4; ++m) { const int k = 16 * m + fr; q1[0][m] = *(const LAS v2u*)(my + (k + 1) * 40); q2[0][m] = *(const LAS v2u*)(my + k * 40); }
+        asm volatile("" ::: "memory");
+#pragma unroll
+        for (int m = 0; m < 4; ++m) *(LAS v2u*)(my + (2 + 16 * m + fr) * 40) = vq[1][m];
+        asm volatile("s_waitcnt lgkmcnt(0)" ::: "memory");
+#pragma unroll
+        for (int m = 0; m < 4; ++m) { const int k = 16 * m + fr; int r1 = k + 1, r2 = k; if (k < 1) r1 = 67; if (k < 2) r2 = 66 + k;
+            q1[1][m] = *(const LAS v2u*)(my + r1 * 40); q2[1][m] = *(const LAS v2u*)(my + r2 * 40); }
+#pragma unroll
+        for (int ai = 0; ai < 2; ++ai)
 #pragma unroll
             for (int m = 0; m < 4; ++m) {
                 const int k = 16 * m + fr;
-                int r1 = k + 1, r2 = k;
-                if (ai == 1) { if (k < 1) r1 = 67; if (k < 2) r2 = 66 + k; }
-                const f32x4 p1 = unpk(*(const LAS v2u*)(my + r1 * 40)), p2 = unpk(*(const LAS v2u*)(my + r2 * 40)), v = unpk(vq[ai][m]);
-#ifdef DBG_NOPREV
-                const f32x4 cv = w2 * v + (w1 * p1 + w0 * p2) * 0.0f;
-#else
+                const f32x4 p1 = unpk(q1[ai][m]), p2 = unpk(q2[ai][m]), v = unpk(vq[ai][m]);
                 const f32x4 cv = w2 * v + w1 * p1 + w0 * p2;
-#endif
-#ifdef DBG_Y0
-                const f32x4 y = gt[ai][m] * cv * 0.0f;
-#else
                 const f32x4 y = gt[ai][m] * cv;
-#endif
                 const int row = u.pm * 256 + ai * 128 + wr * 64 + k;
                 v2u wy; wy.x = pk2(y[0], y[1]); wy.y = pk2(y[2], y[3]);
                 *(v2u*)(Y + (size_t)row * CE + ch0) = wy;
@@ -405,7 +430,6 @@
                     *(f32x4*)(side + ((size_t)u.pm * 6 + 2 + fr) * CE + ch0) = cv;
                 }
             }
-        }
     }
 };
 struct Resid {
@@ -494,7 +518,7 @@
 #pragma unroll
                 for (int bj = 0; bj < 2; ++bj)
 #pragma unroll
-                    for (int n = 0; n < 2; ++n) pre[i][bj][n] = *(const v2u*)(xb + off0 + (size_t)((i >> 2) * 128 + (i & 3) * 16) * DM + bj * 128 + n * 16);
+                    for (int n = 0; n < 2; ++n) pre[i][bj][n] = EP_LD((const v2u*)(xb + off0 + (size_t)((i >> 2) * 128 + (i & 3) * 16) * DM + bj * 128 + n * 16));
 #pragma unroll
             for (int i = 0; i < 8; ++i) {
                 const int ai = i >> 2, m = i & 3;
@@ -519,7 +543,8 @@
 };
 struct QKV {
     static constexpr bool PERM = true, AFTER_DRAIN = false, DUP = (DUP_EPI != 0);
-    const float* ssq; bf16_t* Q; bf16_t* K; bf16_t* Vv; const float* qg; const float* kg; LAS unsigned char* lds0;
+    const float* ssq; bf16_t* Q; bf16_t* K; bf16_t* Vv; const float* qg; const float* kg; LAS unsigned char* lds0; int sh; bf16_t* scratch = nullptr; bool probe = false;
+    __device__ __forceinline__ void set_probe() { probe = true; }
     template <class Sched> __device__ __forceinline__ void begin(LAS unsigned char* lds, const Sched& S, int tid) const {
         fill_rstab(lds, ssq, S, tid);
         if (tid < 128) ((LAS float*)(lds + GTAB_OFF))[tid] = tid < 64 ? qg[tid] * QSCALE : kg[tid - 64];
@@ -548,7 +573,10 @@
                     f32x4 a = v[bj][0], b = v[bj][1];
                     if (nrm) { a = a * (bj == 0 ? g00 : g10) * rn; b = b * (bj == 0 ? g01 : g11) * rn; }
                     v4u w; w.x = pk2(a[0], a[1]); w.y = pk2(a[2], a[3]); w.z = pk2(b[0], b[1]); w.w = pk2(b[2], b[3]);
-                    *(v4u*)(base + (size_t)row * DM + h * HD + 32 * bj + 8 * fq) = w;
+                    #if DUP_EPI == 2
+                    if (probe) st16(scratch + (size_t)blockIdx.x * 65536 + (size_t)(row & 255) * 256 + (h & 3) * 64 + 32 * bj + 8 * fq, w); else
+#endif
+                    st16(base + hm_row(row, h, sh) + 32 * bj + 8 * fq, w);
                 }
             }
     }
@@ -558,44 +586,63 @@
     const float* ssq; const bf16_t* O0; const bf16_t* O1; const bf16_t* O2; const float* lse; bf16_t* Y; LAS unsigned char* lds0;
     struct RowIn { v4u a[2], b[2], c[2]; float l0, l1, l2; };
     __device__ __forceinline__ void load_row(RowIn& r, int row, int h, int fq) const {
-        const size_t off = (size_t)row * DM + h * HD + 8 * fq;
+        const size_t off0 = hm_row(row, h, 0) + 8 * fq, off1 = hm_row(row, h, 2) + 8 * fq, off2 = hm_row(row, h, 4) + 8 * fq;
         r.l0 = lse[((size_t)0 * MROWS + row) * 16 + h]; r.l1 = lse[((size_t)1 * MROWS + row) * 16 + h]; r.l2 = lse[((size_t)2 * MROWS + row) * 16 + h];
 #pragma unroll
-        for (int bj = 0; bj < 2; ++bj) { r.a[bj] = *(const v4u*)(O0 + off + 32 * bj); r.b[bj] = *(const v4u*)(O1 + off + 32 * bj); r.c[bj] = *(const v4u*)(O2 + off + 32 * bj); }
+        for (int bj = 0; bj < 2; ++bj) { r.a[bj] = EP_LD((const v4u*)(O0 + off0 + 32 * bj)); r.b[bj] = EP_LD((const v4u*)(O1 + off1 + 32 * bj)); r.c[bj] = EP_LD((const v4u*)(O2 + off2 + 32 * bj)); }
     }
     template <class Sched> __device__ __forceinline__ void begin(LAS unsigned char* lds, const Sched& S, int tid) const { fill_rstab(lds, ssq, S, tid); }
     __device__ __forceinline__ void operator()(const f32x4 (&acc)[2][2][4][2], const Unit& u, int wr, int wc, int fr, int fq, int ui) const {
         const int h = u.pn * 4 + wc, row0 = u.pm * 256 + wr * 64 + fr;
-        RowIn in[2];
-        load_row(in[0], row0, h, fq);
+        RowIn in[4];
+        load_row(in[0], row0, h, fq); load_row(in[1], row0 + 16, h, fq);
         float rsv[2][4]; tab_rs(lds0, ui, wr, fr, rsv);
+        v4u szp[2][4][2];
+#pragma unroll
+        for (int ai = 0; ai < 2; ++ai)
+#pragma unroll
+            for (int m = 0; m < 4; ++m)
+#pragma unroll
+                for (int bj = 0; bj < 2; ++bj) {
+                    const f32x4 z0 = acc[ai][bj][m][0] * rsv[ai][m], z1 = acc[ai][bj][m][1] * rsv[ai][m];
+                    float s[8];
+#pragma unroll
+                    for (int k = 0; k < 4; ++k) { s[k] = z0[k] * sigmoidf_(z0[k]); s[4 + k] = z1[k] * sigmoidf_(z1[k]); }
+                    szp[ai][m][bj] = (v4u){pk2(s[0], s[1]), pk2(s[2], s[3]), pk2(s[4], s[5]), pk2(s[6], s[7])};
+                }
+        load_row(in[2], row0 + 32, h, fq); load_row(in[3], row0 + 48, h, fq);
 #pragma unroll
         for (int i = 0; i < 8; ++i) {
             const int ai = i >> 2, m = i & 3, row = row0 + ai * 128 + m * 16;
-            if (i + 1 < 8) load_row(in[(i + 1) & 1], row0 + ((i + 1) >> 2) * 128 + ((i + 1) & 3) * 16, h, fq);
-            const RowIn& r = in[i & 1];
-            const float rs = rsv[ai][m];
+            const RowIn& r = in[i & 3];
             const float mx = fmaxf(r.l0, fmaxf(r.l1, r.l2));
             float w0 = __builtin_amdgcn_exp2f(r.l0 - mx), w1 = __builtin_amdgcn_exp2f(r.l1 - mx), w2 = __builtin_amdgcn_exp2f(r.l2 - mx);
             const float inv = __builtin_amdgcn_rcpf(w0 + w1 + w2); w0 *= inv; w1 *= inv; w2 *= inv;
 #pragma unroll
             for (int bj = 0; bj < 2; ++bj) {
-                const v4u a = r.a[bj], b = r.b[bj], c = r.c[bj];
-                float o[8];
-#pragma unroll
-                for (int k = 0; k < 4; ++k) { o[2 * k] = w0 * bflo(a[k]) + w1 * bflo(b[k]) + w2 * bflo(c[k]); o[2 * k + 1] = w0 * bfhi(a[k]) + w1 * bfhi(b[k]) + w2 * bfhi(c[k]); }
-                const f32x4 z0 = acc[ai][bj][m][0] * rs, z1 = acc[ai][bj][m][1] * rs;
-                float y[8];
-#pragma unroll
-                for (int k = 0; k < 4; ++k) { y[k] = o[k] * z0[k] * sigmoidf_(z0[k]); y[4 + k] = o[4 + k] * z1[k] * sigmoidf_(z1[k]); }
-                v4u w; w.x = pk2(y[0], y[1]); w.y = pk2(y[2], y[3]); w.z = pk2(y[4], y[5]); w.w = pk2(y[6], y[7]);
-                *(v4u*)(Y + (size_t)row * DM + h * HD + 32 * bj + 8 * fq) = w;
+                const v4u a = r.a[bj], b = r.b[bj], c = r.c[bj], sp = szp[ai][m][bj];
+                v4u w;
+#pragma unroll
+                for (int k = 0; k < 4; ++k) {
+                    const float ol = w0 * bflo(a[k]) + w1 * bflo(b[k]) + w2 * bflo(c[k]), oh = w0 * bfhi(a[k]) + w1 * bfhi(b[k]) + w2 * bfhi(c[k]);
+                    w[k] = pk2(ol * bflo(sp[k]), oh * bfhi(sp[k]));
+                }
+                st16(Y + (size_t)row * DM + h * HD + 32 * bj + 8 * fq, w);
             }
+            if (i + 4 < 8) load_row(in[i & 3], row0 + 128 + m * 16, h, fq);
         }
     }
 };
 }
 
+#ifndef P0_NT
+#define P0_NT 0
+#endif
+#if P0_NT
+#define P0_LD(p) __builtin_nontemporal_load(p)
+#else
+#define P0_LD(p) (*(p))
+#endif
 template <int MODE> __device__ __forceinline__ int wt_dest_row(int n) {
     if (MODE == 1) { const int type = n >> 11, e = n & 2047, pn = e >> 6, el = e & 63; return 256 * pn + 128 * (type >> 1) + 32 * (el >> 4) + 16 * (type & 1) + (el & 15); }
     if (MODE == 3) { const int blk = n >> 10, r = n & 1023, h = r >> 6, d = r & 63; return blk * 1024 + 256 * (h >> 2) + 128 * (d >> 5) + 32 * (h & 3) + (d & 31); }
@@ -606,7 +653,7 @@
     const int kr = lane >> 4, c4 = lane & 15;
     f32x4 v[16];
 #pragma unroll
-    for (int i = 0; i < 16; ++i) v[i] = *(const GAS f32x4*)(W + (size_t)(k0 + 4 * i + kr) * N + n0 + 4 * c4);
+    for (int i = 0; i < 16; ++i) v[i] = P0_LD((const GAS f32x4*)(W + (size_t)(k0 + 4 * i + kr) * N + n0 + 4 * c4));
 #pragma unroll
     for (int i = 0; i < 16; ++i) { const float s = scale ? scale[k0 + 4 * i + kr] : 1.0f; LAS float* d = scr + (4 * i + kr) * 65 + 4 * c4;
         d[0] = v[i][0] * s; d[1] = v[i][1] * s; d[2] = v[i][2] * s; d[3] = v[i][3] * s; }
@@ -622,21 +669,24 @@
     const float *x, *conv_norm, *conv_w_in, *conv_w, *conv_w_out, *attn_norm, *attn_w_in, *q_gain, *k_gain, *attn_w_out, *rel_bias;
     float* out; unsigned char* ws;
 };
-__device__ __forceinline__ void p0_weights(const Ptrs& P, int j, LAS unsigned char* lds, int vcu, int G, int wave, int lane) {
+template <int PART> __device__ __forceinline__ void p0_weights(const Ptrs& P, int j, LAS unsigned char* lds, int vcu, int G, int wave, int lane) {
     LAS float* scr = (LAS float*)(lds + wave * 16640);
     const int gw = vcu * 8 + wave, NGW = G * 8;
     bf16* W1 = (bf16*)(P.ws + WS_W1); bf16* W2 = (bf16*)(P.ws + WS_W2); bf16* W3 = (bf16*)(P.ws + WS_W3); bf16* W4 = (bf16*)(P.ws + WS_W4);
-    constexpr int I1 = (DM / 64) * (CN / 64), I2 = (CE / 64) * (DM / 64), I3 = (DM / 64) * (AN / 64), I4 = (DM / 64) * (DM / 64), IL = I1 + I2 + I3 + I4;
-    for (int it = gw; it < IL; it += NGW) {
-        int r = it;
-        if (r < I1) { p0_transpose_item<1>(P.conv_w_in + (size_t)j * DM * CN, DM, CN, P.conv_norm + j * DM, W1, scr, r, lane); continue; } r -= I1;
-        if (r < I2) { p0_transpose_item<0>(P.conv_w_out + (size_t)j * CE * DM, CE, DM, nullptr, W2, scr, r, lane); continue; } r -= I2;
-        if (r < I3) { p0_transpose_item<3>(P.attn_w_in + (size_t)j * DM * AN, DM, AN, P.attn_norm + j * DM, W3, scr, r, lane); continue; } r -= I3;
-        p0_transpose_item<0>(P.attn_w_out + (size_t)j * DM * DM, DM, DM, nullptr, W4, scr, r, lane);
+    constexpr int I1 = (DM / 64) * (CN / 64), I2 = (CE / 64) * (DM / 64), I3 = (DM / 64) * (AN / 64), I4 = (DM / 64) * (DM / 64);
+    if constexpr (PART == 0) {
+        for (int it = gw; it < I1; it += NGW) p0_transpose_item<1>(P.conv_w_in + (size_t)j * DM * CN, DM, CN, P.conv_norm + j * DM, W1, scr, it, lane);
+    } else {
+        for (int it = gw; it < I2 + I3 + I4; it += NGW) {
+            int r = it;
+            if (r < I2) { p0_transpose_item<0>(P.conv_w_out + (size_t)j * CE * DM, CE, DM, nullptr, W2, scr, r, lane); continue; } r -= I2;
+            if (r < I3) { p0_transpose_item<3>(P.attn_w_in + (size_t)j * DM * AN, DM, AN, P.attn_norm + j * DM, W3, scr, r, lane); continue; } r -= I3;
+            p0_transpose_item<0>(P.attn_w_out + (size_t)j * DM * DM, DM, DM, nullptr, W4, scr, r, lane);
+        }
     }
 }
 __device__ __forceinline__ void p0_prologue(const Ptrs& P, LAS unsigned char* lds, int vcu, int G, int wave, int lane, int tid) {
-    p0_weights(P, 0, lds, vcu, G, wave, lane);
+    p0_weights<0>(P, 0, lds, vcu, G, wave, lane);
     const int gw = vcu * 8 + wave, NGW = G * 8;
     bf16* XB = (bf16*)(P.ws + WS_XB); float* SSQ = (float*)(P.ws + WS_SSQ);
     for (int m = 2 * gw; m < MROWS; m += 2 * NGW) {
@@ -644,7 +694,7 @@
         GAS v2u* o8 = (GAS v2u*)(XB + (size_t)m * DM) + lane;
         f32x4 v[8];
 #pragma unroll
-        for (int jj = 0; jj < 8; ++jj) v[jj] = xr[64 * jj];
+        for (int jj = 0; jj < 8; ++jj) v[jj] = P0_LD(xr + 64 * jj);
         float s0 = 0.f, s1 = 0.f;
 #pragma unroll
         for (int jj = 0; jj < 8; ++jj) { const f32x4 t = v[jj]; const float q = (t.x * t.x + t.y * t.y) + (t.z * t.z + t.w * t.w); if (jj < 4) s0 += q; else s1 += q;
@@ -675,64 +725,65 @@
 typedef float f32x16 __attribute__((ext_vector_type(16)));
 typedef short s16x4 __attribute__((ext_vector_type(4)));
 typedef short v4i16_t __attribute__((ext_vector_type(4)));
-constexpr int L_K = 0, L_V = 49152, L_B = 98304, L_O = 118784, L_END = 151552, L_WS = 161536 + 256;
-static_assert(L_O + 8 * 4096 == L_END && L_B + 5 * 4096 == L_O, "attention LDS map");
+constexpr int L_K0 = 0, L_KSZ = 49152, L_V = 98304, L_T = 147456, L_END = 148480, L_WS = 161536 + 256;
 __device__ __forceinline__ int crow(int r, int hi) { return (r & 3) + 8 * (r >> 2) + 4 * hi; }
 __device__ __forceinline__ s16x4 vtr(LAS const unsigned char* p) { return __builtin_bit_cast(s16x4, __builtin_amdgcn_ds_read_tr16_b64_v4i16((LAS v4i16_t*)p)); }
 __device__ __forceinline__ float swapmax(float m) { auto rr = __builtin_amdgcn_permlane32_swap(__float_as_uint(m), __float_as_uint(m), false, false); return fmaxf(__uint_as_float(rr[0]), __uint_as_float(rr[1])); }
 __device__ __forceinline__ float swapsum(float m) { auto rr = __builtin_amdgcn_permlane32_swap(__float_as_uint(m), __float_as_uint(m), false, false); return __uint_as_float(rr[0]) + __uint_as_float(rr[1]); }
-
 #define ATT_BAR() asm volatile("s_waitcnt lgkmcnt(0)\n\ts_barrier" ::: "memory")
 __device__ __forceinline__ void glds16(const void* gsrc, unsigned lds_dst) { unsigned keep;
-    asm volatile("s_mov_b32 %0, m0\n\ts_mov_b32 m0, %2\n\ts_nop 0\n\tglobal_load_lds_dwordx4 %1, off\n\ts_mov_b32 m0, %0" : "=&s"(keep) : "v"(gsrc), "s"(lds_dst) : "memory"); }
+    asm volatile("s_mov_b32 %0, m0\n\ts_mov_b32 m0, %2\n\ts_nop 0\n\tglobal_load_lds_dwordx4 %1, off nt\n\ts_mov_b32 m0, %0" : "=&s"(keep) : "v"(gsrc), "s"(lds_dst) : "memory"); }
 template <int DIL> struct Job {
-    int bh, c, n0, h; size_t rowb;
-    __device__ __forceinline__ void decode(int id) { constexpr int CPC = (SEQ / DIL) / 256; bh = id >> 4; const int sub = id & 15; c = sub / CPC; n0 = (sub % CPC) * 256; h = bh & 15; rowb = (size_t)(bh >> 4) * SEQ; }
+    int bh, c, n0, h; size_t rowb, base;
+    __device__ __forceinline__ void decode(int id) { constexpr int CPC = (SEQ / DIL) / 256; bh = id >> 4; const int sub = id & 15; c = sub / CPC; n0 = (sub % CPC) * 256; h = bh & 15; rowb = (size_t)(bh >> 4) * SEQ;
+        base = ((size_t)bh * SEQ + (size_t)c * (SEQ / DIL)) * HD; }
 };
-template <int DIL, bool ISV> __device__ __forceinline__ void issue_kv(LAS unsigned char* lds, const bf16* src, const Job<DIL>& J, int w, int lane) {
+template <int DIL, bool ISV> __device__ __forceinline__ void issue_kv(LAS unsigned char* lds, int dst_off, const bf16* src, const Job<DIL>& J, int w, int lane) {
 #pragma unroll
     for (int i = 0; i < 6; ++i) {
         const int kb = w * 6 + i, row = kb * 8 + (lane >> 3), pc = lane & 7;
         int pos = J.n0 - 128 + row; pos = pos < 0 ? 0 : pos;
-        const size_t ro = (J.rowb + (size_t)pos * DIL + J.c) * DM + J.h * HD;
+        const size_t ro = J.base + (size_t)pos * HD;
         const int sw = ISV ? ((((pc >> 2) ^ ((row >> 1) & 1)) * 32) + (pc & 3) * 8) : ((pc ^ ((row >> 1) & 7)) * 8);
-        glds16(src + ro + sw, (unsigned)__builtin_amdgcn_readfirstlane((int)((unsigned)(uintptr_t)lds + (ISV ? L_V : L_K) + kb * 1024)));
+        glds16(src + ro + sw, (unsigned)__builtin_amdgcn_readfirstlane((int)((unsigned)(uintptr_t)lds + dst_off + kb * 1024)));
     }
 }
 __device__ __forceinline__ void ld16_asm(bf16x8& dst, const bf16* p) { asm volatile("global_load_dwordx4 %0, %1, off" : "=v"(dst) : "v"(p) : "memory"); }
 
-template <int DIL> __device__ __forceinline__ void phase(LAS unsigned char* lds, const bf16* QO, bf16* OUT, const bf16* Kg, const bf16* Vg, const float* biasT  , float* lse  , int vcu, int G) {
+template <int DIL> __device__ __forceinline__ void phase(LAS unsigned char* lds, const bf16* QO, bf16* OUT, const bf16* Kg, const bf16* Vg, const float* biasT  , float* lse  , int vcu, int G, int jlo = 0, int jhi = 4) {
     const int tid = threadIdx.x, lane = tid & 63, r32 = lane & 31, hi = lane >> 5;
     const int w = __builtin_amdgcn_readfirstlane(tid >> 6);
     constexpr int NJS = BATCH * NH * 16;
-    int id = vcu * 4;
-    if (id >= NJS) return;
+    int id = vcu * 4 + jlo;
+    if (id >= NJS || jlo >= jhi) return;
     Job<DIL> J; J.decode(id);
     bf16x8 q0, q1, q2, q3;
-    issue_kv<DIL, false>(lds, Kg, J, w, lane);
-    { const bf16* qp = QO + (J.rowb + (size_t)(J.n0 + 32 * w + r32) * DIL + J.c) * DM + J.h * HD + hi * 8; ld16_asm(q0, qp); ld16_asm(q1, qp + 16); ld16_asm(q2, qp + 32); ld16_asm(q3, qp + 48); }
-    issue_kv<DIL, true>(lds, Vg, J, w, lane);
+    int kcur = L_K0;
+    issue_kv<DIL, false>(lds, kcur, Kg, J, w, lane);
+    { const bf16* qp = QO + J.base + (size_t)(J.n0 + 32 * w + r32) * HD + hi * 8; ld16_asm(q0, qp); ld16_asm(q1, qp + 16); ld16_asm(q2, qp + 32); ld16_asm(q3, qp + 48); }
+    issue_kv<DIL, true>(lds, L_V, Vg, J, w, lane);
     int cur_bh = -1; bool first = true;
     for (;;) {
-        const int nid = id + (((id & 3) == 3) ? (G * 4 - 3) : 1);
+        const int nid = id + (((id & 3) == jhi - 1) ? (G * 4 - (jhi - 1 - jlo)) : 1);
         const bool has_next = nid < NJS;
         Job<DIL> JN; JN.decode(has_next ? nid : id);
         if (J.bh != cur_bh) {
             cur_bh = J.bh;
-#pragma unroll
-            for (int i = 0; i < 10; ++i) {
-                const int e = tid + 512 * i, j = e >> 10, rem = e & 1023, rg = rem >> 8, ln = (rem & 255) >> 2, i4 = rem & 3;
-                const int r = 4 * rg + i4, a = ln & 31, hh = ln >> 5, kk = 32 * j + crow(r, hh), step = 128 + a - kk;
-                float val = -INFINITY;
-                if (step >= 0 && step <= 128) val = biasT[J.h * 132 + step];
-                ((LAS float*)(lds + L_B))[e] = val;
-            }
+            if (tid < 192) { const int step = tid - 32; ((LAS float*)(lds + L_T))[tid] = (step >= 0 && step <= 128) ? biasT[J.h * 132 + step] : -INFINITY; }
         }
         if (first) { first = false; asm volatile("s_waitcnt vmcnt(6)" : "+v"(q0), "+v"(q1), "+v"(q2), "+v"(q3) :: "memory"); }
         ATT_BAR();
-        const int n0 = J.n0, h = J.h, c = J.c; const size_t rowb = J.rowb;
+        const int knext = kcur ^ L_KSZ;
+        bf16x8 n0q, n1q, n2q, n3q;
+        if (has_next) {
+            issue_kv<DIL, false>(lds, knext, Kg, JN, w, lane);
+            const bf16* qp = QO + JN.base + (size_t)(JN.n0 + 32 * w + r32) * HD + hi * 8; ld16_asm(n0q, qp); ld16_asm(n1q, qp + 16); ld16_asm(n2q, qp + 32); ld16_asm(n3q, qp + 48);
+        }
+        const int n0 = J.n0, h = J.h, c = J.c; const size_t rowb = J.rowb, jbase = J.base;
         const size_t qrow = rowb + (size_t)(n0 + 32 * w + r32) * DIL + c;
         const int jstart = (n0 == 0 && w < 4) ? 4 - w : 0;
+        const LAS float* tp = (const LAS float*)(lds + L_T) + (5 + r32 - 4 * hi);
+        const LAS unsigned char* kp = lds + kcur + (32 * w + r32) * 128;
         f32x16 S[5];
 #pragma unroll
         for (int j = 0; j < 5; ++j) {
@@ -742,20 +793,14 @@
             } else {
                 f32x16 cinit;
 #pragma unroll
-                for (int rg = 0; rg < 4; ++rg) { const f32x4 t = *(const LAS f32x4*)(lds + L_B + j * 4096 + rg * 1024 + lane * 16); cinit[4 * rg] = t[0]; cinit[4 * rg + 1] = t[1]; cinit[4 * rg + 2] = t[2]; cinit[4 * rg + 3] = t[3]; }
+                for (int r = 0; r < 16; ++r) cinit[r] = tp[155 - 32 * j - (r & 3) - 8 * (r >> 2)];
 #pragma unroll
                 for (int d0 = 0; d0 < 4; ++d0) {
-                    const bf16x8 kf = *(const LAS bf16x8*)(lds + L_K + (32 * w + 32 * j + r32) * 128 + (((2 * d0 + hi) ^ ((r32 >> 1) & 7)) * 16));
+                    const bf16x8 kf = *(const LAS bf16x8*)(kp + 32 * j * 128 + (((2 * d0 + hi) ^ ((r32 >> 1) & 7)) * 16));
                     cinit = __builtin_amdgcn_mfma_f32_32x32x16_bf16(kf, d0 == 0 ? q0 : (d0 == 1 ? q1 : (d0 == 2 ? q2 : q3)), cinit, 0, 0, 0);
                 }
                 S[j] = cinit;
             }
-        }
-        ATT_BAR();
-        bf16x8 n0q, n1q, n2q, n3q;
-        if (has_next) {
-            issue_kv<DIL, false>(lds, Kg, JN, w, lane);
-            const bf16* qp = QO + (JN.rowb + (size_t)(JN.n0 + 32 * w + r32) * DIL + JN.c) * DM + JN.h * HD + hi * 8; ld16_asm(n0q, qp); ld16_asm(n1q, qp + 16); ld16_asm(n2q, qp + 32); ld16_asm(n3q, qp + 48);
         }
         float m = -INFINITY;
 #pragma unroll
@@ -791,14 +836,14 @@
                 }
             }
         ATT_BAR();
-        if (has_next) issue_kv<DIL, true>(lds, Vg, JN, w, lane);
+        if (has_next) issue_kv<DIL, true>(lds, L_V, Vg, JN, w, lane);
         LAS float* wsf = (LAS float*)(lds + L_WS) + w * 64;
         if (hi == 0) { wsf[r32] = lsum; lse[qrow * 16 + h] = m + log2f(lsum); }
         asm volatile("s_waitcnt lgkmcnt(0)" ::: "memory");
         float rli[16];
 #pragma unroll
         for (int r = 0; r < 16; ++r) rli[r] = __builtin_amdgcn_rcpf(wsf[crow(r, hi)]);
-        LAS bf16* stg = (LAS bf16*)(lds + L_O) + w * 2048;
+        LAS bf16* stg = (LAS bf16*)(lds + kcur) + w * 2048;
 #pragma unroll
         for (int r = 0; r < 16; ++r) { const int orow = crow(r, hi);
 #pragma unroll
@@ -806,10 +851,10 @@
         asm volatile("s_waitcnt lgkmcnt(0)" ::: "memory");
 #pragma unroll
         for (int i = 0; i < 4; ++i) { const int row = i * 8 + (lane >> 3), ch = lane & 7; const v4u v = *(const LAS v4u*)(stg + row * 64 + ch * 8);
-            *(v4u*)(OUT + (rowb + (size_t)(n0 + 32 * w + row) * DIL + c) * DM + h * HD + ch * 8) = v; }
+            st16(OUT + jbase + (size_t)(n0 + 32 * w + row) * HD + ch * 8, v); }
         if (!has_next) break;
         asm volatile("s_waitcnt vmcnt(6)" : "+v"(n0q), "+v"(n1q), "+v"(n2q), "+v"(n3q) :: "memory");
-        id = nid; J = JN; q0 = n0q; q1 = n1q; q2 = n2q; q3 = n3q;
+        id = nid; J = JN; q0 = n0q; q1 = n1q; q2 = n2q; q3 = n3q; kcur = knext;
     }
     asm volatile("s_waitcnt vmcnt(0) lgkmcnt(0)\n\ts_barrier" ::: "memory");
 }
@@ -827,6 +872,24 @@
 #endif
 #ifndef DUP_RES
 #define DUP_RES 0
+#endif
+#ifndef DUP_A2
+#define DUP_A2 0
+#endif
+#ifndef DUP_A3
+#define DUP_A3 0
+#endif
+#ifndef ATT_SPLIT
+#define ATT_SPLIT 4
+#endif
+#ifndef DUP_EPI
+#define DUP_EPI 0
+#endif
+#ifndef PARITY_EXPR
+#define PARITY_EXPR ((bx & 1) != 0)
+#endif
+#ifndef ONE_ALIGN
+#define ONE_ALIGN false
 #endif
 #ifndef DUP_BAR
 #define DUP_BAR 0
@@ -840,8 +903,7 @@
 struct PhaseDesc { int kind, j, g; };
 __host__ __device__ constexpr PhaseDesc phase_desc(int ph) {
     if (ph == 0) return {PK_P0A, 0, 0};
-    if (ph == 9) return {PK_P0B, 1, 0};
-    const int j = ph >= 10 ? 1 : 0, s = ph - (j ? 10 : 1);
+    const int j = ph >= 9 ? 1 : 0, s = ph - (j ? 9 : 1);
     switch (s) {
         case 0: return {PK_C1, j, 0};
         case 1: return {PK_C3, j, 0};
@@ -861,14 +923,14 @@
     bf16* XB = (bf16*)(ws + WS_XB); float* SSQ = (float*)(ws + WS_SSQ);
     bf16* QO = (bf16*)(ws + WS_QO) + (size_t)G1 * MROWS * DM;
     pg8::Gemm gm{XB, (const bf16*)(ws + WS_W3) + (size_t)G1 * 3072 * DM, MROWS, 3072, DM}; pg8::StaticOrder S; S.init(MROWS, 3072, G, bx);
-    epi::QKV E{SSQ, QO, (bf16*)(ws + kbuf_off(G1)), (bf16*)(ws + vbuf_off(G1)), args.in[7] + (J * NG + G1) * HD, args.in[8] + (J * NG + G1) * HD, lds};
+    epi::QKV E{SSQ, QO, (bf16*)(ws + kbuf_off(G1)), (bf16*)(ws + vbuf_off(G1)), args.in[7] + (J * NG + G1) * HD, args.in[8] + (J * NG + G1) * HD, lds, 2 * G1, (DUP_EPI != 0 && G1 == 0) ? (bf16*)(ws + WS_QO) + (size_t)2 * MROWS * DM : nullptr};
     pg8::gemm_phase<epi::QKV, pg8::StaticOrder, GEMM_ALIGN, GEMM_SP2>(lds, gm, S, E);
 }
-template <int G0> __device__ __forceinline__ void run_attn(const Args& args, LAS unsigned char* lds, int vcu, int G) {
+template <int G0> __device__ __forceinline__ void run_attn(const Args& args, LAS unsigned char* lds, int vcu, int G, int jlo = 0, int jhi = 4) {
     unsigned char* ws = args.ws;
     constexpr int dil = G0 == 0 ? 1 : (G0 == 1 ? 4 : 16);
     bf16* QO = (bf16*)(ws + WS_QO) + (size_t)G0 * MROWS * DM;
-    attn::phase<dil>(lds, QO, QO, (const bf16*)(ws + kbuf_off(G0)), (const bf16*)(ws + vbuf_off(G0)), (const float*)(ws + WS_BIAS) + G0 * NH * 132, (float*)(ws + WS_LSE) + (size_t)G0 * MROWS * 16, vcu, G);
+    attn::phase<dil>(lds, QO, QO, (const bf16*)(ws + kbuf_off(G0)), (const bf16*)(ws + vbuf_off(G0)), (const float*)(ws + WS_BIAS) + G0 * NH * 132, (float*)(ws + WS_LSE) + (size_t)G0 * MROWS * 16, vcu, G, jlo, jhi);
 }
 
 template <int PH> __device__ __forceinline__ void run_phase(const Args& args, LAS unsigned char* lds) {
@@ -884,11 +946,17 @@
         P.x = args.in[0]; P.conv_norm = args.in[1]; P.conv_w_in = args.in[2]; P.conv_w = args.in[3]; P.conv_w_out = args.in[4]; P.attn_norm = args.in[5];
         P.attn_w_in = args.in[6]; P.q_gain = args.in[7]; P.k_gain = args.in[8]; P.attn_w_out = args.in[9]; P.rel_bias = args.in[10]; P.out = args.out; P.ws = args.ws;
         if constexpr (D.kind == PK_P0A) p0_prologue(P, lds, vcu, G, wave, lane, tid);
-        else p0_weights(P, 1, lds, vcu, G, wave, lane);
+        else p0_weights<0>(P, 1, lds, vcu, G, wave, lane);
     } else if constexpr (D.kind == PK_C1) {
+        Ptrs P;
+        P.x = args.in[0]; P.conv_norm = args.in[1]; P.conv_w_in = args.in[2]; P.conv_w = args.in[3]; P.conv_w_out = args.in[4]; P.attn_norm = args.in[5];
+        P.attn_w_in = args.in[6]; P.q_gain = args.in[7]; P.k_gain = args.in[8]; P.attn_w_out = args.in[9]; P.rel_bias = args.in[10]; P.out = args.out; P.ws = args.ws;
+        const bool conv_first = PARITY_EXPR;
+        if (conv_first) { p0_weights<1>(P, j, lds, vcu, G, wave, lane); __syncthreads(); }
         pg8::Gemm g{XB, (const bf16*)(ws + WS_W1), MROWS, CN, DM}; pg8::StaticOrder S; S.init(MROWS, CN, G, bx);
         epi::ConvFused E{SSQ, (bf16*)(ws + WS_CG), args.in[3] + (size_t)j * 3 * CE, (float*)(ws + WS_SIDE), lds + XCH_OFF};
         pg8::gemm_phase<epi::ConvFused, pg8::StaticOrder, true, GEMM_SP2>(lds, g, S, E);
+        if (!conv_first) p0_weights<1>(P, j, lds, vcu, G, wave, lane);
     } else if constexpr (D.kind == PK_C3 || D.kind == PK_A4) {
         constexpr bool C3 = D.kind == PK_C3; constexpr int K = C3 ? CE : DM;
         const bf16* A = (const bf16*)(ws + (C3 ? WS_CG : WS_Y));
@@ -900,24 +968,39 @@
         if constexpr (RMODE == 1 && (DUP_RES == 1) == C3) { epi::ResidB<RMODE> E2{args.in[0], args.out, XB, SSQ, (bf16*)(ws + WS_VB)}; pg8::gemm_phase<epi::ResidB<RMODE>, pg8::StaticOrder, false, true>(lds, g, S, E2); }
 #endif
         epi::ResidB<RMODE> E{args.in[0], args.out, XB, SSQ, XB};
-        pg8::gemm_phase<epi::ResidB<RMODE>, pg8::StaticOrder, false, true>(lds, g, S, E);
+        pg8::gemm_phase<epi::ResidB<RMODE>, pg8::StaticOrder, ONE_ALIGN, true>(lds, g, S, E);
     } else if constexpr (D.kind == PK_A1) {
-        run_qkv_gemm<j, 0>(args, lds, G, bx);
+        if constexpr (j == 0) {
+            Ptrs P;
+            P.x = args.in[0]; P.conv_norm = args.in[1]; P.conv_w_in = args.in[2]; P.conv_w = args.in[3]; P.conv_w_out = args.in[4]; P.attn_norm = args.in[5];
+            P.attn_w_in = args.in[6]; P.q_gain = args.in[7]; P.k_gain = args.in[8]; P.attn_w_out = args.in[9]; P.rel_bias = args.in[10]; P.out = args.out; P.ws = args.ws;
+            const bool conv_first = PARITY_EXPR;
+            if (conv_first) { p0_weights<0>(P, 1, lds, vcu, G, wave, lane); __syncthreads(); }
+            run_qkv_gemm<j, 0>(args, lds, G, bx);
+            if (!conv_first) p0_weights<0>(P, 1, lds, vcu, G, wave, lane);
+        } else run_qkv_gemm<j, 0>(args, lds, G, bx);
     } else if constexpr (D.kind == PK_A1A2) {
 #if PARITY_SPLIT
-        const bool attn_first = ((bx >> 3) & 1) != 0;
+        const bool attn_first = PARITY_EXPR;
 #else
         const bool attn_first = false;
 #endif
-        if (attn_first) { run_attn<D.g>(args, lds, vcu, G); run_qkv_gemm<j, D.g + 1>(args, lds, G, bx); }
+        if (attn_first) { run_attn<D.g>(args, lds, vcu, G, 0, ATT_SPLIT); run_qkv_gemm<j, D.g + 1>(args, lds, G, bx); run_attn<D.g>(args, lds, vcu, G, ATT_SPLIT, 4); }
         else            { run_qkv_gemm<j, D.g + 1>(args, lds, G, bx); run_attn<D.g>(args, lds, vcu, G); }
     } else if constexpr (D.kind == PK_A2) {
+#if DUP_A2
+        { constexpr int dil = 16; bf16* QO = (bf16*)(ws + WS_QO) + (size_t)2 * MROWS * DM;
+          attn::phase<dil>(lds, QO, (bf16*)(ws + WS_VB), (const bf16*)(ws + kbuf_off(2)), (const bf16*)(ws + vbuf_off(2)), (const float*)(ws + WS_BIAS) + 2 * NH * 132, (float*)(ws + WS_LSE) + (size_t)2 * MROWS * 16, vcu, G); }
+#endif
         run_attn<D.g>(args, lds, vcu, G);
     } else if constexpr (D.kind == PK_A3) {
         const bf16* O0 = (const bf16*)(ws + WS_QO); const bf16* O1 = O0 + (size_t)MROWS * DM; const bf16* O2 = O1 + (size_t)MROWS * DM;
         pg8::Gemm g{XB, (const bf16*)(ws + WS_W3) + (size_t)QKVC * DM, MROWS, DM, DM}; pg8::StaticOrder S; S.init(MROWS, DM, G, bx);
         epi::ZMerge E{SSQ, O0, O1, O2, (const float*)(ws + WS_LSE), (bf16*)(ws + WS_Y), lds};
+#if DUP_A3
         pg8::gemm_phase<epi::ZMerge, pg8::StaticOrder, false, true>(lds, g, S, E);
+#endif
+        pg8::gemm_phase<epi::ZMerge, pg8::StaticOrder, ONE_ALIGN, true>(lds, g, S, E);
     }
 }
 
@@ -936,7 +1019,7 @@
 #else
 #define RUN(k) if (lo <= (k) && (k) < hi) { run_phase<(k)>(args, lds); if ((k) + 1 < hi) xcd_barrier(bar); }
 #endif
-    RUN(0) RUN(1) RUN(2) RUN(3) RUN(4) RUN(5) RUN(6) RUN(7) RUN(8) RUN(9) RUN(10) RUN(11) RUN(12) RUN(13) RUN(14) RUN(15) RUN(16) RUN(17)
+    RUN(0) RUN(1) RUN(2) RUN(3) RUN(4) RUN(5) RUN(6) RUN(7) RUN(8) RUN(9) RUN(10) RUN(11) RUN(12) RUN(13) RUN(14) RUN(15) RUN(16)
 #undef RUN
 }
 
@@ -948,6 +1031,7 @@
         if (hipGetDevice(&dev) != hipSuccess || hipDeviceGetAttribute(&cus, hipDeviceAttributeMultiprocessorCount, dev) != hipSuccess) { grid = -1; return; }
         if (hipFuncSetAttribute((const void*)mk_fwd, hipFuncAttributeMaxDynamicSharedMemorySize, LDS_BYTES) != hipSuccess) { fprintf(stderr, "kernel_launch: hipFuncSetAttribute failed\n"); grid = -1; return; }
         if (hipOccupancyMaxActiveBlocksPerMultiprocessor(&per_cu, (const void*)mk_fwd, 512, LDS_BYTES) != hipSuccess || per_cu < 1) { fprintf(stderr, "kernel_launch: occupancy query says %d blocks per CU; nothing launched\n", per_cu); (void)hipGetLastError(); grid = -1; return; }
+        if (cus < 256) { fprintf(stderr, "kernel_launch: built for >= 256 CUs (per-phase LDS tables hold 8 units per workgroup); %d found; nothing launched\n", cus); grid = -1; return; }
         grid = cus;
     }
     if (grid < 0) return;
```

Measured after the change: 1.544 ms (median of 3 runs). -3.7%, faster.
